# Performance work log

Hardware: AMD Instinct MI355X
Metric: run time of the kernel (lower is better)

The kernel has to match this reference:

```python
"""Two consecutive layers of a hybrid bidirectional trunk for a latent diffusion /
flow-matching generator with an un-noised context prefix.

Inputs:
  x      (BATCH, SEQ, D_MODEL)      noisy latent tokens (flattened grid, GRID_W columns)
  c      (BATCH, D_MODEL)           per-sample conditioning vector
  ctx    (BATCH, CTX_LEN, D_MODEL)  context tokens (plain sequence, no positions)
  c_ctx  (D_MODEL,)                 learned modulation vector used for context tokens
  all per-layer parameters are stacked on a leading DEPTH axis
Output:
  (BATCH, SEQ, D_MODEL) latent stream after DEPTH layers.

Each layer: half-step SwiGLU -> parallel gated token mixing (differential attention,
bidirectional Mamba-2 SSD, bidirectional S5) -> half-step SwiGLU. Every sub-layer is
adaLN-modulated (shift/scale/gate) and followed by a DeepNorm post-LayerNorm.
"""
import math
import jax
import jax.numpy as jnp
from jax import lax
import numpy as np

D_MODEL = 2048
BATCH = 4
SEQ = 4096
DEPTH = 2

GRID_W = 64
CTX_LEN = 256

DN_ALPHA = (2 * DEPTH) ** 0.25
DN_BETA = (8 * DEPTH) ** -0.25
N_SUB = 3
N_MOD = 3 * N_SUB
FFN_HALF = 0.5
D_FF = 5632
LN_EPS = 1e-5
RMS_EPS = 1e-6

BRANCH_W = D_MODEL // 2
N_BRANCH = 3

ATT_DH = 64
ATT_DV = 2 * ATT_DH
ATT_HEADS = BRANCH_W // ATT_DV
ATT_QK_W = ATT_HEADS * 2 * ATT_DH
ATT_BLOCK = 128
ROPE_BASE = 10000.0
ROPE_FREQS = ATT_DH // 4
LAMBDA_INIT_BASE = 0.8
LAMBDA_INIT_SPAN = 0.6
LAMBDA_INIT_RATE = 0.3

SSD_P = 64
SSD_HEADS = BRANCH_W // SSD_P
SSD_GROUPS = 4
SSD_HPG = SSD_HEADS // SSD_GROUPS
SSD_N = 128
SSD_CONV = 5
SSD_CHUNK = 128
SSD_INNER = SSD_HEADS * SSD_P
SSD_BC_W = SSD_GROUPS * SSD_N
SSD_XBC_W = SSD_INNER + 2 * SSD_BC_W
SSD_NORM_GROUP = SSD_INNER // SSD_GROUPS

S5_CH = BRANCH_W
S5_GROUP_CH = 16
S5_GROUPS = S5_CH // S5_GROUP_CH
S5_N = 64

IN_SPLITS = (ATT_QK_W, ATT_QK_W, ATT_HEADS * ATT_DV, SSD_INNER, SSD_XBC_W,
             2 * SSD_HEADS, S5_CH, N_BRANCH * D_MODEL)
IN_COLS = sum(IN_SPLITS)


def split_cols(t, sizes):
    cuts = [int(v) for v in np.cumsum(sizes)[:-1]]
    return jnp.split(t, cuts, axis=-1)


def flip_time(t, direction):
    return jnp.flip(t, axis=1) if direction else t


def layer_norm(t, g, b):
    tf = t.astype(jnp.float32)
    mu = jnp.mean(tf, axis=-1, keepdims=True)
    var = jnp.mean(jnp.square(tf - mu), axis=-1, keepdims=True)
    return ((tf - mu) * lax.rsqrt(var + LN_EPS) * g + b).astype(t.dtype)


def rms_norm(t, w):
    tf = t.astype(jnp.float32)
    return (tf * lax.rsqrt(jnp.mean(jnp.square(tf), axis=-1, keepdims=True) + RMS_EPS) * w).astype(t.dtype)


def swiglu(h, w1, w3, w2):
    return (jax.nn.silu(h @ w1) * (h @ w3)) @ w2


def adaln(m, j):
    return m[..., 3 * j, :], m[..., 3 * j + 1, :], m[..., 3 * j + 2, :]


def modulate(t, shift, scale):
    return t * (1.0 + scale) + shift


def post_norm(t, update, g, b):
    return layer_norm(DN_ALPHA * t + update, g, b)


def half_ffn(t, m, j, w1, w3, w2, g, b):
    shift, scale, gate = adaln(m, j)
    return post_norm(t, FFN_HALF * gate * swiglu(modulate(t, shift, scale), w1, w3, w2), g, b)


def axial_rope_tables(seq_len):
    rows = seq_len // GRID_W
    row = jnp.repeat(jnp.arange(rows), GRID_W)
    col = jnp.tile(jnp.arange(GRID_W), rows)
    inv = ROPE_BASE ** (-jnp.arange(ROPE_FREQS, dtype=jnp.float32) / ROPE_FREQS)
    ang = jnp.stack([row[:, None] * inv, col[:, None] * inv], axis=1)
    return jnp.cos(ang), jnp.sin(ang)


def apply_axial_rope(t, cos, sin):
    tr = t.astype(jnp.float32).reshape(*t.shape[:-1], 2, 2, ROPE_FREQS)
    t1, t2 = tr[..., 0, :], tr[..., 1, :]
    cs, sn = cos[:, None, None], sin[:, None, None]
    out = jnp.stack([t1 * cs - t2 * sn, t2 * cs + t1 * sn], axis=-2)
    return out.reshape(t.shape).astype(t.dtype)


def diff_attention(q, k, v, qc, kc, vc, lam_vec, subln_w, lam_init):
    bsz, seq = q.shape[:2]
    cos, sin = axial_rope_tables(seq)
    q = apply_axial_rope(q, cos, sin)
    k = apply_axial_rope(k, cos, sin)
    lv = lam_vec.astype(jnp.float32)
    lam = jnp.exp(jnp.sum(lv[0] * lv[1])) - jnp.exp(jnp.sum(lv[2] * lv[3])) + lam_init
    k_all = jnp.concatenate([kc, k], axis=1)
    v_all = jnp.concatenate([vc, v], axis=1)

    def attend(qb, kk, vv):
        s = jnp.einsum('bqhjd,bkhjd->bhjqk', qb, kk, preferred_element_type=jnp.float32) * (ATT_DH ** -0.5)
        p = jax.nn.softmax(s, axis=-1)
        a = p[:, :, 0] - lam * p[:, :, 1]
        return jnp.einsum('bhqk,bkhe->bqhe', a.astype(vv.dtype), vv)

    n_blk = seq // ATT_BLOCK
    q_blocks = q.reshape(bsz, n_blk, ATT_BLOCK, ATT_HEADS, 2, ATT_DH).swapaxes(0, 1)
    o = lax.map(lambda qb: attend(qb, k_all, v_all), q_blocks)
    o = o.swapaxes(0, 1).reshape(bsz, seq, ATT_HEADS, ATT_DV)
    oc = attend(qc, kc, vc)

    def heads_out(t):
        return (rms_norm(t, subln_w) * (1.0 - lam_init)).reshape(*t.shape[:2], ATT_HEADS * ATT_DV)

    return heads_out(o), heads_out(oc)


def dwconv_centred(u, w, b):
    out = lax.conv_general_dilated(
        u, w[:, None, :].astype(u.dtype), window_strides=(1,),
        padding=((SSD_CONV // 2, SSD_CONV // 2),),
        dimension_numbers=('NWC', 'WIO', 'NWC'), feature_group_count=u.shape[-1])
    return out + b.astype(u.dtype)


def ssd_chunked(xs, dt, a, bm, cm, h0):
    """xs (B,T,G,E,P), dt (B,T,G,E) f32, a (G,E), bm/cm (B,T,G,N), h0 (B,G,E,P,N).
    h_t = exp(dt_t a) h_{t-1} + dt_t B_t x_t ;  y_t = C_t h_t.  Returns y (B,T,G,E,P), h_T."""
    bsz, T, G, E, P = xs.shape
    N = bm.shape[-1]
    L = SSD_CHUNK
    nc = T // L
    f32 = jnp.float32
    xdt = (xs.astype(f32) * dt[..., None]).reshape(bsz, nc, L, G, E, P)
    bc = bm.astype(f32).reshape(bsz, nc, L, G, N)
    cc = cm.astype(f32).reshape(bsz, nc, L, G, N)
    da = (dt * a).reshape(bsz, nc, L, G, E).transpose(0, 1, 3, 4, 2)
    da_cs = jnp.cumsum(da, axis=-1)
    seg = da_cs[..., :, None] - da_cs[..., None, :]
    lower = jnp.tril(jnp.ones((L, L), dtype=bool))
    decay = jnp.where(lower, jnp.exp(jnp.where(lower, seg, 0.0)), 0.0)
    cb = jnp.einsum('bclgn,bcsgn->bcgls', cc, bc)
    y_diag = jnp.einsum('bcgels,bcsgep->bclgep', cb[:, :, :, None] * decay, xdt)
    to_end = jnp.exp(da_cs[..., -1:] - da_cs).transpose(0, 1, 4, 2, 3)
    states = jnp.einsum('bclgn,bclgep->bcgepn', bc, xdt * to_end[..., None])
    chunk_decay = jnp.exp(da_cs[..., -1])

    def carry_step(h, inp):
        dec, st = inp
        return h * dec[..., None, None] + st, h

    h_last, h_prev = lax.scan(carry_step, h0.astype(f32),
                              (chunk_decay.swapaxes(0, 1), states.swapaxes(0, 1)))
    h_prev = h_prev.swapaxes(0, 1)
    from_start = jnp.exp(da_cs).transpose(0, 1, 4, 2, 3)[..., None]
    y_off = jnp.einsum('bclgn,bcgepn->bclgep', cc, h_prev) * from_start
    return (y_diag + y_off).reshape(bsz, T, G, E, P), h_last


def mamba2_mixer(z, xbc, dt, zc, xbcc, dtc, conv_w, conv_b, a_log, dt_bias, d_skip, norm_w):
    f32 = jnp.float32
    a = -jnp.exp(a_log.astype(f32)).reshape(2, SSD_GROUPS, SSD_HPG)
    dsk = d_skip.astype(f32).reshape(SSD_GROUPS, SSD_HPG, 1)

    def prep(xbc_t, dt_t):
        bsz, T = xbc_t.shape[:2]
        xbc_t = jax.nn.silu(dwconv_centred(xbc_t, conv_w, conv_b))
        xs, bm, cm = split_cols(xbc_t, (SSD_INNER, SSD_BC_W, SSD_BC_W))
        xs = xs.reshape(bsz, T, SSD_GROUPS, SSD_HPG, SSD_P)
        bm = bm.reshape(bsz, T, SSD_GROUPS, SSD_N)
        cm = cm.reshape(bsz, T, SSD_GROUPS, SSD_N)
        dts = jax.nn.softplus(dt_t.astype(f32).reshape(bsz, T, 2, SSD_GROUPS, SSD_HPG)
                              + dt_bias.astype(f32).reshape(2, SSD_GROUPS, SSD_HPG))
        return xs, bm, cm, dts

    xs, bm, cm, dts = prep(xbc, dt)
    xsc, bmc, cmc, dtsc = prep(xbcc, dtc)
    y = xs.astype(f32) * dsk
    yc = xsc.astype(f32) * dsk
    h0 = jnp.zeros((xs.shape[0], SSD_GROUPS, SSD_HPG, SSD_P, SSD_N), f32)
    for direction in range(2):
        fl = lambda t: flip_time(t, direction)
        y_c, h_c = ssd_chunked(fl(xsc), fl(dtsc[:, :, direction]), a[direction], fl(bmc), fl(cmc), h0)
        y_l, _ = ssd_chunked(fl(xs), fl(dts[:, :, direction]), a[direction], fl(bm), fl(cm), h_c)
        yc = yc + fl(y_c)
        y = y + fl(y_l)

    def gate_norm(y_t, z_t):
        bsz, T = z_t.shape[:2]
        gated = y_t.reshape(bsz, T, SSD_INNER) * jax.nn.silu(z_t.astype(f32))
        normed = rms_norm(gated.reshape(bsz, T, SSD_GROUPS, SSD_NORM_GROUP),
                          norm_w.reshape(SSD_GROUPS, SSD_NORM_GROUP))
        return normed.reshape(bsz, T, SSD_INNER).astype(z_t.dtype)

    return gate_norm(y, z), gate_norm(yc, zc)


def complex_affine_combine(e1, e2):
    a1r, a1i, b1r, b1i = e1
    a2r, a2i, b2r, b2i = e2
    return (a1r * a2r - a1i * a2i, a1r * a2i + a1i * a2r,
            a2r * b1r - a2i * b1i + b2r, a2r * b1i + a2i * b1r + b2i)


def s5_scan(u, lam_re, lam_im, log_step, b_re, b_im, c_re, c_im, h0_re, h0_im):
    """u (B,T,G,16) f32; lam (G,N); log_step (G,); b (G,N,16); c (G,16,N); h0 (B,G,N).
    Returns Re(C h_t) (B,T,G,16) and the final complex state."""
    T = u.shape[1]
    step = jnp.exp(log_step)[:, None]
    mag = jnp.exp(lam_re * step)
    ang = lam_im * step
    ab_re, ab_im = mag * jnp.cos(ang), mag * jnp.sin(ang)
    den = lam_re * lam_re + lam_im * lam_im
    k_re = ((ab_re - 1.0) * lam_re + ab_im * lam_im) / den
    k_im = (ab_im * lam_re - (ab_re - 1.0) * lam_im) / den
    bb_re = k_re[..., None] * b_re - k_im[..., None] * b_im
    bb_im = k_re[..., None] * b_im + k_im[..., None] * b_re
    bu_re = jnp.einsum('btgh,gnh->btgn', u, bb_re)
    bu_im = jnp.einsum('btgh,gnh->btgn', u, bb_im)
    a_re = jnp.broadcast_to(ab_re, (1, T) + ab_re.shape)
    a_im = jnp.broadcast_to(ab_im, (1, T) + ab_im.shape)
    p_re, p_im, h_re, h_im = lax.associative_scan(
        complex_affine_combine, (a_re, a_im, bu_re, bu_im), axis=1)
    h_re, h_im = (h_re + p_re * h0_re[:, None] - p_im * h0_im[:, None],
                  h_im + p_re * h0_im[:, None] + p_im * h0_re[:, None])
    y = jnp.einsum('btgn,ghn->btgh', h_re, c_re) - jnp.einsum('btgn,ghn->btgh', h_im, c_im)
    return y, h_re[:, -1], h_im[:, -1]


def s5_mixer(u, uc, lam_re, lam_im, log_step, b_re, b_im, c_re, c_im, d_skip, glu_w, glu_b):
    f32 = jnp.float32
    grp = lambda t: t.astype(f32).reshape(*t.shape[:2], S5_GROUPS, S5_GROUP_CH)
    ug, ucg = grp(u), grp(uc)
    dsk = d_skip.astype(f32).reshape(S5_GROUPS, S5_GROUP_CH)
    y, yc = ug * dsk, ucg * dsk
    zeros = jnp.zeros((u.shape[0], S5_GROUPS, S5_N), f32)
    for direction in range(2):
        fl = lambda t: flip_time(t, direction)
        prm = [t[direction].astype(f32) for t in (lam_re, lam_im, log_step, b_re, b_im, c_re, c_im)]
        y_c, hc_re, hc_im = s5_scan(fl(ucg), *prm, zeros, zeros)
        y_l, _, _ = s5_scan(fl(ug), *prm, hc_re, hc_im)
        yc = yc + fl(y_c)
        y = y + fl(y_l)

    def glu(t):
        t = jax.nn.gelu(t.reshape(*t.shape[:2], S5_CH))
        return (t * jax.nn.sigmoid(t @ glu_w + glu_b)).astype(u.dtype)

    return glu(y), glu(yc)


def token_mixer(h, hc, w_in, att_lam, att_subln, lam_init, conv_w, conv_b, a_log, dt_bias,
                ssd_d, ssd_norm, lam_re, lam_im, log_step, b_re, b_im, c_re, c_im,
                s5_d, glu_w, glu_b, w_branch, w_out):
    q, k, v, z, xbc, dt, u, g = split_cols(h @ w_in, IN_SPLITS)
    qc, kc, vc, zc, xbcc, dtc, uc, gc = split_cols(hc @ w_in, IN_SPLITS)
    qk_heads = lambda t: t.reshape(*t.shape[:2], ATT_HEADS, 2, ATT_DH)
    v_heads = lambda t: t.reshape(*t.shape[:2], ATT_HEADS, ATT_DV)
    o_att, oc_att = diff_attention(qk_heads(q), qk_heads(k), v_heads(v),
                                   qk_heads(qc), qk_heads(kc), v_heads(vc),
                                   att_lam, att_subln, lam_init)
    o_ssd, oc_ssd = mamba2_mixer(z, xbc, dt, zc, xbcc, dtc, conv_w, conv_b, a_log, dt_bias, ssd_d, ssd_norm)
    o_s5, oc_s5 = s5_mixer(u, uc, lam_re, lam_im, log_step, b_re, b_im, c_re, c_im, s5_d, glu_w, glu_b)

    def merge(branches, gate_logits):
        br = jnp.stack([t.astype(gate_logits.dtype) for t in branches], axis=-2)
        gates = jax.nn.sigmoid(gate_logits.reshape(*gate_logits.shape[:-1], N_BRANCH, D_MODEL))
        mixed = jnp.sum(gates * jnp.einsum('btjc,jcd->btjd', br, w_branch), axis=-2)
        return mixed @ w_out

    return merge((o_att, o_ssd, o_s5), g), merge((oc_att, oc_ssd, oc_s5), gc)


def setup_inputs(seed: int = 0) -> dict:
    key = jax.random.key(seed)
    keys = jax.random.split(key, 40)
    kit = iter(range(40))
    f32 = jnp.float32
    L, D = DEPTH, D_MODEL

    def nrm(shape, scale):
        return jax.random.normal(keys[next(kit)], shape, f32) * scale

    def unif(shape, lo, hi):
        return jax.random.uniform(keys[next(kit)], shape, f32, lo, hi)

    x = nrm((BATCH, SEQ, D), 1.0)
    c = nrm((BATCH, D), 1.0)
    ctx = nrm((BATCH, CTX_LEN, D), 1.0)
    c_ctx = nrm((D,), 1.0)
    w_mod = nrm((L, D, N_MOD * D), D ** -0.5)
    b_mod = nrm((L, N_MOD * D), 0.01)
    ln_g = 1.0 + nrm((L, N_SUB, D), 0.02)
    ln_b = nrm((L, N_SUB, D), 0.02)
    ffn_w1 = nrm((L, 2, D, D_FF), D ** -0.5)
    ffn_w3 = nrm((L, 2, D, D_FF), D ** -0.5)
    ffn_w2 = nrm((L, 2, D_FF, D), DN_BETA * D_FF ** -0.5)
    w_in = nrm((L, D, IN_COLS), D ** -0.5)
    att_lam = nrm((L, 4, ATT_DH), 0.1)
    att_subln = 1.0 + nrm((L, ATT_DV), 0.02)
    ssd_conv_w = nrm((L, SSD_CONV, SSD_XBC_W), SSD_CONV ** -0.5)
    ssd_conv_b = nrm((L, SSD_XBC_W), 0.01)
    ssd_a_log = jnp.log(unif((L, 2, SSD_HEADS), 1.0, 16.0))
    dt0 = jnp.exp(unif((L, 2, SSD_HEADS), math.log(1e-3), math.log(1e-1)))
    ssd_dt_bias = dt0 + jnp.log(-jnp.expm1(-dt0))
    ssd_d = 1.0 + nrm((L, SSD_HEADS), 0.02)
    ssd_norm = 1.0 + nrm((L, SSD_INNER), 0.02)
    s5_lam_re = -0.5 * jnp.exp(nrm((L, 2, S5_GROUPS, S5_N), 0.02))
    s5_lam_im = math.pi * jnp.arange(S5_N, dtype=f32) + nrm((L, 2, S5_GROUPS, S5_N), 0.01)
    s5_log_step = unif((L, 2, S5_GROUPS), math.log(1e-3), math.log(1e-1))
    s5_b_re = nrm((L, 2, S5_GROUPS, S5_N, S5_GROUP_CH), (2 * S5_GROUP_CH) ** -0.5)
    s5_b_im = nrm((L, 2, S5_GROUPS, S5_N, S5_GROUP_CH), (2 * S5_GROUP_CH) ** -0.5)
    s5_c_re = nrm((L, 2, S5_GROUPS, S5_GROUP_CH, S5_N), S5_N ** -0.5)
    s5_c_im = nrm((L, 2, S5_GROUPS, S5_GROUP_CH, S5_N), S5_N ** -0.5)
    s5_d = nrm((L, S5_CH), 1.0)
    s5_glu_w = nrm((L, S5_CH, S5_CH), S5_CH ** -0.5)
    s5_glu_b = nrm((L, S5_CH), 0.01)
    w_branch = nrm((L, N_BRANCH, BRANCH_W, D), DN_BETA * BRANCH_W ** -0.5)
    w_out = nrm((L, D, D), DN_BETA * D ** -0.5)
    return {"x": x, "c": c, "ctx": ctx, "c_ctx": c_ctx, "w_mod": w_mod, "b_mod": b_mod,
            "ln_g": ln_g, "ln_b": ln_b, "ffn_w1": ffn_w1, "ffn_w3": ffn_w3, "ffn_w2": ffn_w2,
            "w_in": w_in, "att_lam": att_lam, "att_subln": att_subln,
            "ssd_conv_w": ssd_conv_w, "ssd_conv_b": ssd_conv_b, "ssd_a_log": ssd_a_log,
            "ssd_dt_bias": ssd_dt_bias, "ssd_d": ssd_d, "ssd_norm": ssd_norm,
            "s5_lam_re": s5_lam_re, "s5_lam_im": s5_lam_im, "s5_log_step": s5_log_step,
            "s5_b_re": s5_b_re, "s5_b_im": s5_b_im, "s5_c_re": s5_c_re, "s5_c_im": s5_c_im,
            "s5_d": s5_d, "s5_glu_w": s5_glu_w, "s5_glu_b": s5_glu_b,
            "w_branch": w_branch, "w_out": w_out}


def reference(x, c, ctx, c_ctx, w_mod, b_mod, ln_g, ln_b, ffn_w1, ffn_w3, ffn_w2, w_in,
              att_lam, att_subln, ssd_conv_w, ssd_conv_b, ssd_a_log, ssd_dt_bias, ssd_d, ssd_norm,
              s5_lam_re, s5_lam_im, s5_log_step, s5_b_re, s5_b_im, s5_c_re, s5_c_im,
              s5_d, s5_glu_w, s5_glu_b, w_branch, w_out):
    h, hc = x, ctx
    for i in range(DEPTH):
        mod = (jax.nn.silu(c) @ w_mod[i] + b_mod[i]).reshape(c.shape[0], 1, N_MOD, D_MODEL)
        mod_c = (jax.nn.silu(c_ctx) @ w_mod[i] + b_mod[i]).reshape(N_MOD, D_MODEL)
        lam_init = LAMBDA_INIT_BASE - LAMBDA_INIT_SPAN * math.exp(-LAMBDA_INIT_RATE * i)
        h = half_ffn(h, mod, 0, ffn_w1[i, 0], ffn_w3[i, 0], ffn_w2[i, 0], ln_g[i, 0], ln_b[i, 0])
        hc = half_ffn(hc, mod_c, 0, ffn_w1[i, 0], ffn_w3[i, 0], ffn_w2[i, 0], ln_g[i, 0], ln_b[i, 0])
        sh, sc, gt = adaln(mod, 1)
        shc, scc, gtc = adaln(mod_c, 1)
        y, yc = token_mixer(modulate(h, sh, sc), modulate(hc, shc, scc), w_in[i],
                            att_lam[i], att_subln[i], lam_init,
                            ssd_conv_w[i], ssd_conv_b[i], ssd_a_log[i], ssd_dt_bias[i], ssd_d[i], ssd_norm[i],
                            s5_lam_re[i], s5_lam_im[i], s5_log_step[i], s5_b_re[i], s5_b_im[i],
                            s5_c_re[i], s5_c_im[i], s5_d[i], s5_glu_w[i], s5_glu_b[i],
                            w_branch[i], w_out[i])
        h = post_norm(h, gt * y, ln_g[i, 1], ln_b[i, 1])
        h = half_ffn(h, mod, 2, ffn_w1[i, 1], ffn_w3[i, 1], ffn_w2[i, 1], ln_g[i, 2], ln_b[i, 2])
        if i + 1 < DEPTH:
            hc = post_norm(hc, gtc * yc, ln_g[i, 1], ln_b[i, 1])
            hc = half_ffn(hc, mod_c, 2, ffn_w1[i, 1], ffn_w3[i, 1], ffn_w2[i, 1], ln_g[i, 2], ln_b[i, 2])
    return h
```

## Files before the change

### kernel.hip

```cpp
#include <hip/hip_runtime.h>
#include <hip/hip_bf16.h>
#include <cstdio>
#include <cstdint>
#include <cmath>

#ifndef MK_PER_PHASE
#define MK_PER_PHASE 0
#endif

#define LAS __attribute__((address_space(3)))
#define GAS __attribute__((address_space(1)))
typedef unsigned short bf16_t;
typedef short bf16x8 __attribute__((ext_vector_type(8)));
typedef float f32x4 __attribute__((ext_vector_type(4)));
typedef float f32x2 __attribute__((ext_vector_type(2)));
typedef float f32x16 __attribute__((ext_vector_type(16)));
typedef unsigned u32x4 __attribute__((ext_vector_type(4)));
typedef unsigned u32x2 __attribute__((ext_vector_type(2)));
typedef short s16x4 __attribute__((ext_vector_type(4)));

constexpr int NB = 4, SEQ = 4096, CTX = 256, RB = SEQ + CTX  , R = NB * RB  , NPAN = R / 256  , PPB = RB / 256  ;
constexpr int D = 2048, DFF = 5632, N13 = 2 * DFF, NMOD = 9 * D  ;
constexpr int LDP = 13312;
constexpr int NIN = 13568;
constexpr int PQ = 0, PK = 1024, PV = 2048, PZ = 3072, PX = 4096, PU = 6144, PG = 7168;
constexpr float DN_ALPHA = 1.41421356237309515f;
constexpr float LN_EPS = 1e-5f, RMS_EPS = 1e-6f;
constexpr float QSCALE = 0.125f * 1.4426950408889634f;

constexpr size_t MiB = 1u << 20;
constexpr size_t WS_CTL = 0, CTL_ZERO_BYTES = 1 * MiB;
constexpr size_t WS_MOD = 1 * MiB;
constexpr size_t WS_ROPE = 2 * MiB;
constexpr size_t WS_STATS = 2 * MiB + 65536;
constexpr size_t WS_IDENT = 2 * MiB + 262144;
constexpr size_t WS_MODP = 3 * MiB;
constexpr size_t WS_DT = 15 * MiB;
constexpr size_t WS_H = 18 * MiB;
constexpr size_t WS_HC = WS_H + 68 * MiB;
constexpr size_t WS_HM = 154 * MiB;
constexpr size_t WS_PROJ = 222 * MiB;
constexpr size_t WS_O = 664 * MiB;
constexpr size_t WS_YD = 732 * MiB;
constexpr size_t WS_YS = 800 * MiB;
constexpr size_t WS_W = 868 * MiB;
constexpr size_t W_13 = 0, W_2 = 88 * MiB, W_IN = 132 * MiB, W_B = 185 * MiB, W_O = 197 * MiB, W_GLU = 205 * MiB;
constexpr size_t WS_S5ST = 1075 * MiB;
constexpr size_t WS_S5H = 1143 * MiB;
constexpr size_t WS_S5M = 1183 * MiB;
constexpr size_t WS_S5A = 1207 * MiB;
constexpr size_t WS_END = 1208 * MiB;
constexpr int S5M = 1088;
constexpr int CW_BAR = 4096;

__device__ __forceinline__ unsigned cvt_pk_bf16(float lo, float hi) { unsigned r; asm volatile("v_cvt_pk_bf16_f32 %0, %1, %2" : "=v"(r) : "v"(lo), "v"(hi)); return r; }
__device__ __forceinline__ float bflo(unsigned u) { return __uint_as_float(u << 16); }
__device__ __forceinline__ float bfhi(unsigned u) { return __uint_as_float(u & 0xffff0000u); }
__device__ __forceinline__ float bf1(bf16_t h) { return __uint_as_float((unsigned)h << 16); }
typedef _Float16 h16x2 __attribute__((ext_vector_type(2)));
typedef _Float16 h16x4 __attribute__((ext_vector_type(4)));
__device__ __forceinline__ f32x4 ld_h4(const _Float16* p) { const h16x4 h = *(const h16x4*)p; return (f32x4){(float)h[0], (float)h[1], (float)h[2], (float)h[3]}; }
__device__ __forceinline__ void st_h4(_Float16* p, f32x4 v) { h16x4 h; h[0] = (_Float16)v[0]; h[1] = (_Float16)v[1]; h[2] = (_Float16)v[2]; h[3] = (_Float16)v[3]; *(h16x4*)p = h; }
__device__ __forceinline__ float sigmoidf_(float x) { return __builtin_amdgcn_rcpf(1.0f + __builtin_amdgcn_exp2f(-1.4426950408889634f * x)); }
__device__ __forceinline__ float siluf_(float x) { return x * sigmoidf_(x); }
__device__ __forceinline__ int lane_now() { int l; asm volatile("v_mbcnt_lo_u32_b32 %0, -1, 0\n\tv_mbcnt_hi_u32_b32 %0, -1, %0" : "=v"(l)); return l; }
__device__ __forceinline__ float shx(float v, int m, int lane) { return __int_as_float(__builtin_amdgcn_ds_bpermute((lane ^ m) << 2, __float_as_int(v))); }
__device__ __forceinline__ float wave_sum(float v, int lane) {
#pragma unroll
    for (int o = 1; o < 64; o <<= 1) v += shx(v, o, lane);
    return v;
}
#define LDS_WAIT() asm volatile("s_waitcnt lgkmcnt(0)" ::: "memory")
#define VM_WAIT() asm volatile("s_waitcnt vmcnt(0)" ::: "memory")

namespace pg8 {
constexpr int BM = 256, BK = 64, HALF = 128, HTB = HALF * BK * 2, STAGE_BYTES = 8 * HTB, NXCD = 8, WGM = 8, PPB_ = 17;
__host__ __device__ __forceinline__ int lds_byte(int r, int c) { const int st = (r >> 4) * 2 + (c >> 5), rr = r & 15, cc = c & 31, ob = rr * 64 + cc * 2; return st * 1024 + (ob ^ (((ob >> 9) & 1) << 5)); }
__host__ __device__ __forceinline__ void stage_rc(int b, int& R_, int& C_) { const int st = b / 1024, sb = b % 1024, swz = sb ^ (((sb >> 9) & 1) << 5); R_ = (st >> 1) * 16 + swz / 64; C_ = (st & 1) * 32 + (swz % 64) / 2; }

struct Unit { int pm, pn, aux, kt; const char* a; const char* b; };
struct Gemm { int lda, ldb, K; };

__device__ __forceinline__ void xcd_remap(int L, int nM, int nN, int& pm, int& pn) {
    const int nwg = nM * nN; int wgid = L;
    { const int q = nwg / NXCD, r = nwg % NXCD, xcd = wgid % NXCD, off = wgid / NXCD; wgid = (xcd < r ? xcd * (q + 1) : r * (q + 1) + (xcd - r) * q) + off; }
    const int nig = WGM * nN, gid = wgid / nig, fm = gid * WGM, gsz = (nM - fm) < WGM ? (nM - fm) : WGM;
    pm = fm + ((wgid % nig) % gsz); pn = (wgid % nig) / gsz;
}
struct StaticOrder {
    int nM, nN, nwg, G, c, kt, latonly, nctx; const char* A; const char* B; size_t tA, tB;
    __device__ __forceinline__ void init(int nM_, int nN_, int G_, int c_, const void* A_, int lda, const void* B_, int ldb, int K, int latonly_ = 0, int nctx_ = 0) { nM = nM_; nN = nN_; nwg = nM * nN; G = G_; c = c_; kt = K / BK; latonly = latonly_; nctx = nctx_;
        A = (const char*)A_; B = (const char*)B_; tA = (size_t)BM * lda * 2; tB = (size_t)BM * ldb * 2; }
    __device__ __forceinline__ bool next(int i, Unit& u) const {
        const long L = (long)i * G + c;
        if (L < nwg) { xcd_remap((int)L, nM, nN, u.pm, u.pn); if (latonly) u.pm += (u.pm >> 4) + 1; u.aux = 0; u.kt = kt; u.a = A + (size_t)u.pm * tA; u.b = B + (size_t)u.pn * tB; return true; }
        const int x = (int)(L - nwg); if (x >= nctx) return false;
        const int q = x & 3, t2 = x >> 2; u.pm = PPB_ * (t2 / nN); u.pn = t2 % nN; u.aux = 1; u.kt = kt >> 2;
        u.a = A + (size_t)u.pm * tA + (size_t)q * (kt >> 2) * BK * 2; u.b = B + (size_t)u.pn * tB + (size_t)q * (kt >> 2) * BK * 2; return true;
    }
};
template <class Epi, class Sched, int AMODE = 0, bool HOOK = false>
__device__ __forceinline__ void gemm_phase(LAS unsigned char* lds, const Gemm g, const Sched& S, const Epi& E, const int tid) {
    const int wid = __builtin_amdgcn_readfirstlane(tid >> 6), lane = tid & 63, wr = wid >> 2, wc = wid & 3, fr = lane & 15, fq = lane >> 4;
    unsigned voffA[2], voffB[2];
#pragma unroll
    for (int i = 0; i < 2; ++i) { int R_, C_; stage_rc(tid * 16 + i * 8192, R_, C_);
        voffA[i] = (AMODE == 1) ? (unsigned)((R_ * 16 + (C_ >> 4)) * LDP + (C_ & 15)) * 2u : (unsigned)(R_ * g.lda + C_) * 2u; voffB[i] = (unsigned)(R_ * g.ldb + C_) * 2u; }
    const size_t kstep = (size_t)(BK * 2), kstepA = (AMODE == 1) ? (size_t)(4 * LDP * 2) : kstep;
    const size_t hstepA = (AMODE == 1) ? (size_t)HALF * 16 * LDP * 2 : (size_t)HALF * g.lda * 2, hstepB = (size_t)HALF * g.ldb * 2;
    const unsigned ldsw = (unsigned)wid * 1024u;
    const int aoff = lds_byte(wr * 64 + fr, fq * 8), boff = lds_byte(wc * 32 + fr, fq * 8);
#define PG8_SA(b, h) (((b) * 2 + (h)) * HTB)
#define PG8_SB(b, h) ((4 + (b) * 2 + (h)) * HTB)
#define PG8_STAGE(bufoff, gbase, voff) do { _Pragma("unroll") for (int _i = 0; _i < 2; ++_i) \
        __builtin_amdgcn_global_load_lds((const unsigned*)((const char*)(gbase) + (voff)[_i]), (LAS unsigned*)(lds + (bufoff) + ldsw + _i * 8192), 16, 0, 0); } while (0)
#define PG8_LDA(dst, b, h) do { _Pragma("unroll") for (int m = 0; m < 4; ++m) _Pragma("unroll") for (int k = 0; k < 2; ++k) dst[m][k] = *(const LAS bf16x8*)(lds + PG8_SA(b, h) + aoff + m * 2048 + k * 1024); } while (0)
#define PG8_LDB(dst, b, h) do { _Pragma("unroll") for (int n = 0; n < 2; ++n) _Pragma("unroll") for (int k = 0; k < 2; ++k) dst[n][k] = *(const LAS bf16x8*)(lds + PG8_SB(b, h) + boff + n * 2048 + k * 1024); } while (0)
#define PG8_MMA(ai, bj, At, Bt) do { __builtin_amdgcn_s_setprio(1); _Pragma("unroll") for (int m = 0; m < 4; ++m) _Pragma("unroll") for (int n = 0; n < 2; ++n) _Pragma("unroll") for (int k = 0; k < 2; ++k) \
        acc[ai][bj][m][n] = __builtin_amdgcn_mfma_f32_16x16x32_bf16(Bt[n][k], At[m][k], acc[ai][bj][m][n], 0, 0, 0); __builtin_amdgcn_s_setprio(0); } while (0)
#define PG8_WAIT_V(n) asm volatile("s_waitcnt vmcnt(" #n ")" ::: "memory")
#define PG8_WAIT_L(n) asm volatile("s_waitcnt lgkmcnt(" #n ")" ::: "memory")
#define PG8_BAR __builtin_amdgcn_s_barrier()
#define PG8_SCHED __builtin_amdgcn_sched_barrier(0)
    Unit cur, nxt; int ui = 0;
    if (!S.next(0, cur)) return;
    f32x4 acc[2][2][4][2];
#pragma unroll
    for (int a = 0; a < 2; ++a)
#pragma unroll
        for (int b = 0; b < 2; ++b)
#pragma unroll
            for (int m = 0; m < 4; ++m)
#pragma unroll
                for (int n = 0; n < 2; ++n) acc[a][b][m][n] = (f32x4){0.f, 0.f, 0.f, 0.f};
    bf16x8 At[4][2], B0[2][2], B1[2][2];
    const char* cA = cur.a; const char* cB = cur.b;
    PG8_STAGE(PG8_SB(0, 0), cB, voffB); PG8_STAGE(PG8_SB(0, 1), cB + hstepB, voffB); PG8_STAGE(PG8_SA(0, 0), cA, voffA); PG8_STAGE(PG8_SA(0, 1), cA + hstepA, voffA);
    if (wr == 1) PG8_BAR;
    PG8_WAIT_V(2); PG8_BAR;
    PG8_STAGE(PG8_SB(1, 0), cB + kstep, voffB); PG8_STAGE(PG8_SA(1, 0), cA + kstepA, voffA); PG8_STAGE(PG8_SB(1, 1), cB + hstepB + kstep, voffB);
    PG8_WAIT_V(6); PG8_BAR;
    for (;;) {
        const bool has_next = S.next(ui + 1, nxt);
        const char* nA = has_next ? nxt.a : cA; const char* nB = has_next ? nxt.b : cB;
        const int nt = cur.kt;
        for (int t = 0; t < nt; t += 2) {
            const bool last = (t == nt - 2);
            if constexpr (HOOK) { if (t == 16 || t == 32) E.mid(acc, cur, t >> 4, wr, wc); }
            const char* a1 = cA + (size_t)(t + 1) * kstepA;
            const char* a2 = last ? nA : cA + (size_t)(t + 2) * kstepA; const char* b2 = last ? nB : cB + (size_t)(t + 2) * kstep;
            const char* a3 = a2 + kstepA; const char* b3 = b2 + kstep;
            PG8_LDB(B0, 0, 0); PG8_LDB(B1, 0, 1); PG8_SCHED; PG8_LDA(At, 0, 0); PG8_STAGE(PG8_SA(1, 1), a1 + hstepA, voffA);
            PG8_WAIT_V(8); PG8_WAIT_L(0); PG8_BAR; PG8_MMA(0, 0, At, B0); PG8_MMA(0, 1, At, B1); PG8_BAR; PG8_SCHED;
            PG8_LDA(At, 0, 1); PG8_STAGE(PG8_SB(0, 0), b2, voffB); PG8_STAGE(PG8_SB(0, 1), b2 + hstepB, voffB); PG8_STAGE(PG8_SA(0, 0), a2, voffA);
            PG8_WAIT_V(8); PG8_WAIT_L(0); PG8_BAR; PG8_MMA(1, 0, At, B0); PG8_MMA(1, 1, At, B1); PG8_BAR; PG8_SCHED;
            PG8_LDB(B0, 1, 0); PG8_LDB(B1, 1, 1); PG8_SCHED; PG8_LDA(At, 1, 0); PG8_STAGE(PG8_SA(0, 1), a2 + hstepA, voffA);
            PG8_WAIT_V(8); PG8_WAIT_L(0); PG8_BAR; PG8_MMA(0, 0, At, B0); PG8_MMA(0, 1, At, B1); PG8_BAR; PG8_SCHED;
            PG8_LDA(At, 1, 1); PG8_STAGE(PG8_SB(1, 0), b3, voffB); PG8_STAGE(PG8_SB(1, 1), b3 + hstepB, voffB); PG8_STAGE(PG8_SA(1, 0), a3, voffA);
            PG8_WAIT_V(8); PG8_WAIT_L(0); PG8_BAR; PG8_MMA(1, 0, At, B0); PG8_MMA(1, 1, At, B1); PG8_BAR; PG8_SCHED;
        }
        if (wr == 0) PG8_BAR;
        E(acc, cur, wr, wc, fr, fq);
        if (!has_next) break;
#pragma unroll
        for (int a = 0; a < 2; ++a)
#pragma unroll
            for (int b = 0; b < 2; ++b)
#pragma unroll
                for (int m = 0; m < 4; ++m)
#pragma unroll
                    for (int n = 0; n < 2; ++n) acc[a][b][m][n] = (f32x4){0.f, 0.f, 0.f, 0.f};
        cur = nxt; cA = nA; cB = nB; ++ui;
        if (wr == 1) PG8_BAR;
    }
    PG8_WAIT_V(0);
    PG8_BAR;
#undef PG8_SA
#undef PG8_SB
#undef PG8_STAGE
#undef PG8_LDA
#undef PG8_LDB
#undef PG8_MMA
#undef PG8_WAIT_V
#undef PG8_WAIT_L
#undef PG8_BAR
#undef PG8_SCHED
}
}

struct EpiSwiGLU {
    bf16_t* O;
    __device__ __forceinline__ void operator()(const f32x4 (&acc)[2][2][4][2], const pg8::Unit& u, int wr, int wc, int, int) const { const int ln_ = lane_now(); const int fr = ln_ & 15, fq = ln_ >> 4;
        const int row0 = u.pm * 256 + wr * 64 + fr, hc0 = u.pn * 128 + wc * 16 + 4 * fq;
#pragma unroll
        for (int ai = 0; ai < 2; ++ai)
#pragma unroll
            for (int m = 0; m < 4; ++m) { bf16_t* rowp = O + (size_t)(row0 + ai * 128 + m * 16) * DFF + hc0;
#pragma unroll
                for (int bj = 0; bj < 2; ++bj) { const f32x4 a = acc[ai][bj][m][0], b = acc[ai][bj][m][1];
                    u32x2 w; w.x = cvt_pk_bf16(siluf_(a[0]) * b[0], siluf_(a[1]) * b[1]); w.y = cvt_pk_bf16(siluf_(a[2]) * b[2], siluf_(a[3]) * b[3]);
                    *(u32x2*)(rowp + bj * 64) = w; } }
    }
};
struct EpiResid {
    _Float16* H; float* HC; const float* gate; const float* lng; const float* lnb; const float* stats;
    __device__ __forceinline__ void operator()(const f32x4 (&acc)[2][2][4][2], const pg8::Unit& u, int wr, int wc, int, int) const { const int ln_ = lane_now(); const int fr = ln_ & 15, fq = ln_ >> 4;
        const int pp = u.pm % PPB, mi = (pp == 0) ? 4 : (u.pm / PPB);
        const int rl0 = wr * 64 + fr, col0 = u.pn * 256 + wc * 32 + 4 * fq;
        if (u.aux) {
            float* hc = HC + (size_t)(u.pm / PPB) * 256 * D;
#pragma unroll
            for (int bj = 0; bj < 2; ++bj)
#pragma unroll
                for (int n = 0; n < 2; ++n) { const f32x4 gv = *(const f32x4*)(gate + (size_t)mi * NMOD + col0 + bj * 128 + n * 16);
#pragma unroll
                    for (int ai = 0; ai < 2; ++ai)
#pragma unroll
                        for (int m = 0; m < 4; ++m) { float* p = hc + (size_t)(rl0 + ai * 128 + m * 16) * D + col0 + bj * 128 + n * 16; const f32x4 v = gv * acc[ai][bj][m][n];
                            unsafeAtomicAdd(p, v[0]); unsafeAtomicAdd(p + 1, v[1]); unsafeAtomicAdd(p + 2, v[2]); unsafeAtomicAdd(p + 3, v[3]); } }
            return;
        }
#pragma unroll
        for (int bj = 0; bj < 2; ++bj)
#pragma unroll
            for (int n = 0; n < 2; ++n) { const int c = col0 + bj * 128 + n * 16; const f32x4 gv = *(const f32x4*)(gate + (size_t)mi * NMOD + c);
                const f32x4 g4 = *(const f32x4*)(lng + c) * DN_ALPHA, b4 = *(const f32x4*)(lnb + c) * DN_ALPHA;
#pragma unroll
                for (int ai = 0; ai < 2; ++ai)
#pragma unroll
                    for (int m = 0; m < 4; ++m) { const size_t row = (size_t)(u.pm * 256 + rl0 + ai * 128 + m * 16); _Float16* p = H + row * D + c; const f32x4 t = ld_h4(p);
                        const f32x2 st = *(const f32x2*)(stats + row * 2);
                        st_h4(p, (t - st.x) * st.y * g4 + b4 + gv * acc[ai][bj][m][n]); } }
    }
};
struct EpiProj {
    bf16_t* P; float* DT; const float* rc; const float* rs;
    __device__ __forceinline__ void operator()(const f32x4 (&acc)[2][2][4][2], const pg8::Unit& u, int wr, int wc, int, int) const { const int ln_ = lane_now(); const int fr = ln_ & 15, fq = ln_ >> 4;
        const int pp = u.pm % PPB; const int row0 = u.pm * 256 + wr * 64 + fr;
        const int pn = u.pn;
        if (pn == 52) {
            if (wc == 0) {
#pragma unroll
                for (int ai = 0; ai < 2; ++ai)
#pragma unroll
                    for (int m = 0; m < 4; ++m)
#pragma unroll
                        for (int n = 0; n < 2; ++n) *(f32x4*)(DT + (size_t)(row0 + ai * 128 + m * 16) * 32 + n * 16 + 4 * fq) = acc[ai][0][m][n];
            }
            return;
        }
        const int col0 = pn * 256 + wc * 32 + 4 * fq;
        const int mode = (pn < 8) ? ((pp != 0) ? 1 : 0) : ((pn >= 12 && pn < 16) ? 2 : (pn >= 28 ? 3 : 0));
        const float sc = (pn < 4) ? QSCALE : 1.0f;
#pragma unroll
        for (int ai = 0; ai < 2; ++ai)
#pragma unroll
            for (int m = 0; m < 4; ++m) { const int rl = ai * 128 + wr * 64 + m * 16 + fr; bf16_t* rowp = P + (size_t)(u.pm * 256 + rl) * LDP + col0;
                f32x4 cs = (f32x4){1.f, 1.f, 1.f, 1.f}, sn = (f32x4){0.f, 0.f, 0.f, 0.f};
                if (mode == 1) { const int t = (pp - 1) * 256 + rl; const int pos = (wc & 1) ? (t & 63) : (t >> 6); cs = *(const f32x4*)(rc + pos * 16 + 4 * fq); sn = *(const f32x4*)(rs + pos * 16 + 4 * fq); }
#pragma unroll
                for (int bj = 0; bj < 2; ++bj) { f32x4 v0 = acc[ai][bj][m][0], v1 = acc[ai][bj][m][1];
                    if (mode == 1) { const f32x4 o0 = v0 * cs - v1 * sn, o1 = v1 * cs + v0 * sn; v0 = o0; v1 = o1; }
                    else if (mode == 2) {
#pragma unroll
                        for (int e = 0; e < 4; ++e) { v0[e] = siluf_(v0[e]); v1[e] = siluf_(v1[e]); } }
                    else if (mode == 3) {
#pragma unroll
                        for (int e = 0; e < 4; ++e) { v0[e] = sigmoidf_(v0[e]); v1[e] = sigmoidf_(v1[e]); } }
                    if (mode == 3) { unsigned char* gb = (unsigned char*)(P + (size_t)(u.pm * 256 + rl) * LDP + PG) + (col0 - PG) + bj * 128;
                        unsigned q0 = 0, q1 = 0;
#pragma unroll
                        for (int e = 0; e < 4; ++e) { q0 |= (unsigned)fmaxf(__builtin_rintf(v0[e] * 255.0f), 1.0f) << (8 * e); q1 |= (unsigned)fmaxf(__builtin_rintf(v1[e] * 255.0f), 1.0f) << (8 * e); }
                        *(unsigned*)gb = q0; *(unsigned*)(gb + 16) = q1; continue; }
                    v0 = v0 * sc; v1 = v1 * sc;
                    u32x2 w0, w1; w0.x = cvt_pk_bf16(v0[0], v0[1]); w0.y = cvt_pk_bf16(v0[2], v0[3]); w1.x = cvt_pk_bf16(v1[0], v1[1]); w1.y = cvt_pk_bf16(v1[2], v1[3]);
                    *(u32x2*)(rowp + bj * 128) = w0; *(u32x2*)(rowp + bj * 128 + 16) = w1; } }
    }
};
struct EpiGlu {
    bf16_t* P; const float* bias;
    __device__ __forceinline__ void operator()(const f32x4 (&acc)[2][2][4][2], const pg8::Unit& u, int wr, int wc, int, int) const { const int ln_ = lane_now(); const int fr = ln_ & 15, fq = ln_ >> 4;
        const int row0 = u.pm * 256 + wr * 64 + fr, col0 = u.pn * 256 + wc * 32 + 4 * fq;
#pragma unroll
        for (int ai = 0; ai < 2; ++ai)
#pragma unroll
            for (int m = 0; m < 4; ++m) { bf16_t* rowp = P + (size_t)(row0 + ai * 128 + m * 16) * LDP;
#pragma unroll
                for (int bj = 0; bj < 2; ++bj)
#pragma unroll
                    for (int n = 0; n < 2; ++n) { const int c = col0 + bj * 128 + n * 16; const f32x4 bv = *(const f32x4*)(bias + c); const u32x2 tv = *(const u32x2*)(rowp + PU + c);
                        const f32x4 a = acc[ai][bj][m][n] + bv; u32x2 w;
                        w.x = cvt_pk_bf16(bflo(tv.x) * sigmoidf_(a[0]), bfhi(tv.x) * sigmoidf_(a[1])); w.y = cvt_pk_bf16(bflo(tv.y) * sigmoidf_(a[2]), bfhi(tv.y) * sigmoidf_(a[3]));
                        *(u32x2*)(rowp + PK + c) = w; } }
    }
};
struct EpiMerge {
    const bf16_t* P; bf16_t* MIXB;
    static __device__ __forceinline__ int goff(int seg) { return (seg == 0 ? 0 : (seg == 1 ? 4096 : 2048)); }
    __device__ __forceinline__ void mid(f32x4 (&acc)[2][2][4][2], const pg8::Unit& u, int seg, int wr, int wc) const {
        const int ln_ = lane_now(); const int fr = ln_ & 15, fq = ln_ >> 4;
        const int row0 = u.pm * 256 + wr * 64 + fr, col0 = u.pn * 256 + wc * 32 + 4 * fq; const int gp = goff(seg - 1), gn = goff(seg);
#pragma unroll
        for (int ai = 0; ai < 2; ++ai) {
            unsigned a[4][2][2], b[4][2][2];
#pragma unroll
            for (int m = 0; m < 4; ++m) { const unsigned char* rp = (const unsigned char*)(P + (size_t)(row0 + ai * 128 + m * 16) * LDP + PG) + col0;
#pragma unroll
                for (int bj = 0; bj < 2; ++bj)
#pragma unroll
                    for (int n = 0; n < 2; ++n) { a[m][bj][n] = *(const unsigned*)(rp + gp + bj * 128 + n * 16); b[m][bj][n] = *(const unsigned*)(rp + gn + bj * 128 + n * 16); } }
            asm volatile("s_waitcnt vmcnt(0)" ::: "memory");
#pragma unroll
            for (int m = 0; m < 4; ++m)
#pragma unroll
                for (int bj = 0; bj < 2; ++bj)
#pragma unroll
                    for (int n = 0; n < 2; ++n) { f32x4 r;
#pragma unroll
                        for (int e = 0; e < 4; ++e) r[e] = (float)((a[m][bj][n] >> (8 * e)) & 255u) * __builtin_amdgcn_rcpf((float)((b[m][bj][n] >> (8 * e)) & 255u));
                        acc[ai][bj][m][n] = acc[ai][bj][m][n] * r; }
            asm volatile("" ::: "memory"); }
    }
    __device__ __forceinline__ void operator()(const f32x4 (&acc)[2][2][4][2], const pg8::Unit& u, int wr, int wc, int, int) const { const int ln_ = lane_now(); const int fr = ln_ & 15, fq = ln_ >> 4;
        const int row0 = u.pm * 256 + wr * 64 + fr, col0 = u.pn * 256 + wc * 32 + 4 * fq; const int gl = goff(2);
#pragma unroll
        for (int ai = 0; ai < 2; ++ai)
#pragma unroll
            for (int m = 0; m < 4; ++m) { const size_t row = (size_t)(row0 + ai * 128 + m * 16);
#pragma unroll
                for (int bj = 0; bj < 2; ++bj)
#pragma unroll
                    for (int n = 0; n < 2; ++n) { const int c = col0 + bj * 128 + n * 16; const unsigned gv = *(const unsigned*)((const unsigned char*)(P + row * LDP + PG) + gl + c);
                        f32x4 v = acc[ai][bj][m][n];
#pragma unroll
                        for (int e = 0; e < 4; ++e) v[e] *= (float)((gv >> (8 * e)) & 255u) * (1.0f / 255.0f);
                        u32x2 w; w.x = cvt_pk_bf16(v[0], v[1]); w.y = cvt_pk_bf16(v[2], v[3]); *(u32x2*)(MIXB + row * D + c) = w; } }
    }
};

struct S5AOrder {
    int G, c; const char* A; const char* B;
    __device__ __forceinline__ bool next(int i, pg8::Unit& u) const {
        const int idx = i * G + c; if (idx >= 640) return false;
        const int g = idx / 10, r = idx - 10 * g, nt = r / 5, mt = r - 5 * nt;
        u.pm = mt; u.pn = nt; u.aux = g; u.kt = 4; u.a = A + (size_t)(16 * g) * 2 + (size_t)mt * 256 * 16 * LDP * 2; u.b = B + (size_t)(g * 512 + nt * 256) * 256 * 2; return true;
    }
};
struct EpiS5A {
    bf16_t* YL; float* ST;
    __device__ __forceinline__ void operator()(const f32x4 (&acc)[2][2][4][2], const pg8::Unit& u, int wr, int wc, int, int) const { const int ln_ = lane_now(); const int fr = ln_ & 15, fq = ln_ >> 4;
        const int g = u.aux;
#pragma unroll
        for (int ai = 0; ai < 2; ++ai)
#pragma unroll
            for (int m = 0; m < 4; ++m) { const int mr = u.pm * 256 + ai * 128 + wr * 64 + m * 16 + fr; if (mr < S5M) {
#pragma unroll
                for (int bj = 0; bj < 2; ++bj)
#pragma unroll
                    for (int n = 0; n < 2; ++n) { const f32x4 v = acc[ai][bj][m][n];
                        if (u.pn == 0) { const int rho = 8 * bj + 2 * wc + n; u32x2 w; w.x = cvt_pk_bf16(v[0], v[1]); w.y = cvt_pk_bf16(v[2], v[3]); *(u32x2*)(YL + (size_t)(16 * mr + rho) * 1024 + 16 * g + 4 * fq) = w; }
                        else *(f32x4*)(ST + ((size_t)g * S5M + mr) * 256 + bj * 128 + wc * 32 + n * 16 + 4 * fq) = v; } } }
    }
};
struct S5COrder {
    int G, c; const char* A; const char* B;
    __device__ __forceinline__ bool next(int i, pg8::Unit& u) const {
        const int idx = i * G + c; if (idx >= 320) return false;
        const int g = idx / 5, mt = idx - 5 * g;
        u.pm = mt; u.pn = 0; u.aux = g; u.kt = 4; u.a = A + ((size_t)g * 1280 + mt * 256) * 256 * 2; u.b = B + (size_t)g * 256 * 256 * 2; return true;
    }
};
struct EpiS5C {
    const bf16_t* YL; bf16_t* P;
    __device__ __forceinline__ void operator()(const f32x4 (&acc)[2][2][4][2], const pg8::Unit& u, int wr, int wc, int, int) const { const int ln_ = lane_now(); const int fr = ln_ & 15, fq = ln_ >> 4;
        const int g = u.aux;
#pragma unroll
        for (int ai = 0; ai < 2; ++ai)
#pragma unroll
            for (int m = 0; m < 4; ++m) { const int mr = u.pm * 256 + ai * 128 + wr * 64 + m * 16 + fr; if (mr < S5M) {
#pragma unroll
                for (int bj = 0; bj < 2; ++bj)
#pragma unroll
                    for (int n = 0; n < 2; ++n) { const int rho = 8 * bj + 2 * wc + n; const size_t row = (size_t)(16 * mr + rho);
                        const u32x2 yl = *(const u32x2*)(YL + row * 1024 + 16 * g + 4 * fq); f32x4 v = acc[ai][bj][m][n];
                        v[0] += bflo(yl.x); v[1] += bfhi(yl.x); v[2] += bflo(yl.y); v[3] += bfhi(yl.y);
#pragma unroll
                        for (int e = 0; e < 4; ++e) { const float x = v[e]; const float inner = 0.7978845608028654f * (x + 0.044715f * x * x * x); const float th = 1.0f - 2.0f * __builtin_amdgcn_rcpf(1.0f + __builtin_amdgcn_exp2f(2.8853900817779268f * inner)); v[e] = 0.5f * x * (1.0f + th); }
                        u32x2 w; w.x = cvt_pk_bf16(v[0], v[1]); w.y = cvt_pk_bf16(v[2], v[3]); *(u32x2*)(P + row * LDP + PU + 16 * g + 4 * fq) = w; } } }
    }
};

namespace attn128 {
using bf16 = __hip_bfloat16;
constexpr int NW = 8, QBLK = 32, KVBLK = 64, LDQ = LDP, LDK = LDP, LDO = 1024;
constexpr size_t SHM_V = KVBLK * 128 * 2, SHM_K = KVBLK * 64 * 2, SHM_ATTN = 2 * SHM_V + 2 * SHM_K + NW * 64 * 4;
constexpr float THRL = 11.5f;
#define A128_KSWZ(row, colB) ((row) * 128 + ((colB) ^ (((row) & 7) << 4)))
#define A128_SBAR() __builtin_amdgcn_sched_barrier(0)
__device__ __forceinline__ int crow(int r, int hi) { return (r & 3) + 8 * (r >> 2) + 4 * hi; }
__device__ __forceinline__ void partialSM(f32x16& p0, f32x16& p1, float& m_reg, float& mn, float& alpha) {
  float pmax = p0[0];
#pragma unroll
  for (int r = 1; r < 16; ++r) pmax = fmaxf(pmax, p0[r]);
#pragma unroll
  for (int r = 0; r < 16; ++r) pmax = fmaxf(pmax, p1[r]);
  { auto rr = __builtin_amdgcn_permlane32_swap(__float_as_uint(pmax), __float_as_uint(pmax), false, false); pmax = fmaxf(__uint_as_float(rr[0]), __uint_as_float(rr[1])); }
  if (__builtin_expect(__all(pmax - m_reg <= THRL), 1)) { mn = m_reg; alpha = 1.f; }
  else { mn = fmaxf(m_reg, pmax); alpha = __builtin_amdgcn_exp2f(m_reg - mn); m_reg = mn; }
#pragma unroll
  for (int r = 0; r < 16; ++r) { p0[r] = p0[r] - mn; p1[r] = p1[r] - mn; }
#pragma unroll
  for (int r = 0; r < 16; ++r) p0[r] = __builtin_amdgcn_exp2f(p0[r]);
}
__device__ __forceinline__ void finishSM(f32x16& p0, f32x16& p1, float alpha, float& l_reg, bf16x8& pa0, bf16x8& pa1, bf16x8& pa2, bf16x8& pa3) {
#pragma unroll
  for (int r = 0; r < 16; ++r) p1[r] = __builtin_amdgcn_exp2f(p1[r]);
  float ps = 0;
#pragma unroll
  for (int r = 0; r < 16; ++r) ps += p0[r];
#pragma unroll
  for (int r = 0; r < 16; ++r) ps += p1[r];
  { auto rr = __builtin_amdgcn_permlane32_swap(__float_as_uint(ps), __float_as_uint(ps), false, false); ps = __uint_as_float(rr[0]) + __uint_as_float(rr[1]); }
  l_reg = l_reg * alpha + ps;
#define A128_PK4(P, BASE, OUT) do { unsigned a0 = cvt_pk_bf16(P[BASE + 0], P[BASE + 1]), a1 = cvt_pk_bf16(P[BASE + 2], P[BASE + 3]);   \
    unsigned b0 = cvt_pk_bf16(P[BASE + 4], P[BASE + 5]), b1 = cvt_pk_bf16(P[BASE + 6], P[BASE + 7]);                              \
    auto r0 = __builtin_amdgcn_permlane32_swap(a0, b0, false, false); auto r1 = __builtin_amdgcn_permlane32_swap(a1, b1, false, false); \
    u32x4 w = {r0[0], r1[0], r0[1], r1[1]}; OUT = __builtin_bit_cast(bf16x8, w); } while (0)
  A128_PK4(p0, 0, pa0); A128_PK4(p0, 8, pa1); A128_PK4(p1, 0, pa2); A128_PK4(p1, 8, pa3);
#undef A128_PK4
}
__device__ __forceinline__ void qkt(f32x16& p0, f32x16& p1, const char* Ks, const bf16x8* qr, int r32, int hi) {
#pragma unroll
  for (int i = 0; i < 16; ++i) { p0[i] = 0.f; p1[i] = 0.f; }
#pragma unroll
  for (int d0 = 0; d0 < 4; ++d0) { const int cb = (d0 * 16 + hi * 8) * 2;
    const bf16x8 b0 = *reinterpret_cast<const bf16x8*>(Ks + A128_KSWZ(r32, cb));
    const bf16x8 b1 = *reinterpret_cast<const bf16x8*>(Ks + A128_KSWZ(32 + r32, cb));
    p0 = __builtin_amdgcn_mfma_f32_32x32x16_bf16(b0, qr[d0], p0, 0, 0, 0);
    p1 = __builtin_amdgcn_mfma_f32_32x32x16_bf16(b1, qr[d0], p1, 0, 0, 0); }
}
__device__ __forceinline__ int v_st(int k, int c) { const int kk = (k & ~0xC) | ((k & 4) << 1) | ((k & 8) >> 1); return ((kk >> 3) * 4 + (c >> 5)) * 512 + ((kk & 7) * 32 + (c & 31)) * 2; }
__device__ __forceinline__ int v_rd_base(int lane) { return ((lane & 3) << 3) | (((lane >> 2) & 3) << 6) | (((lane >> 4) & 1) << 5) | (((lane >> 5) & 1) << 8); }
constexpr int v_rd_off(int d0, int ks, int half) { return d0 * 512 + ks * 4096 + half * 2048; }
template <int OFF> __device__ __forceinline__ s16x4 tr_read(int vb) { s16x4 r; asm volatile("ds_read_b64_tr_b16 %0, %1 offset:%2" : "=&v"(r) : "v"(vb), "i"(OFF) : "memory"); return r; }
template <int D0> __device__ __forceinline__ void pv_one(f32x16& od, int vb, bf16x8 pa0, bf16x8 pa1, bf16x8 pa2, bf16x8 pa3) {
  const s16x4 l0 = tr_read<v_rd_off(D0, 0, 0)>(vb), h0 = tr_read<v_rd_off(D0, 0, 1)>(vb), l1 = tr_read<v_rd_off(D0, 1, 0)>(vb), h1 = tr_read<v_rd_off(D0, 1, 1)>(vb);
  const s16x4 l2 = tr_read<v_rd_off(D0, 2, 0)>(vb), h2 = tr_read<v_rd_off(D0, 2, 1)>(vb), l3 = tr_read<v_rd_off(D0, 3, 0)>(vb), h3 = tr_read<v_rd_off(D0, 3, 1)>(vb);
  asm volatile("s_waitcnt lgkmcnt(0)" ::: "memory"); A128_SBAR();
#define A128_PK(L, H) (bf16x8){L[0], L[1], L[2], L[3], H[0], H[1], H[2], H[3]}
  od = __builtin_amdgcn_mfma_f32_32x32x16_bf16(pa0, A128_PK(l0, h0), od, 0, 0, 0);
  od = __builtin_amdgcn_mfma_f32_32x32x16_bf16(pa1, A128_PK(l1, h1), od, 0, 0, 0);
  od = __builtin_amdgcn_mfma_f32_32x32x16_bf16(pa2, A128_PK(l2, h2), od, 0, 0, 0);
  od = __builtin_amdgcn_mfma_f32_32x32x16_bf16(pa3, A128_PK(l3, h3), od, 0, 0, 0);
#undef A128_PK
}
__device__ __forceinline__ void pv_d0(f32x16* o, int vb, bf16x8 pa0, bf16x8 pa1, bf16x8 pa2, bf16x8 pa3) {
  pv_one<0>(o[0], vb, pa0, pa1, pa2, pa3); pv_one<1>(o[1], vb, pa0, pa1, pa2, pa3); pv_one<2>(o[2], vb, pa0, pa1, pa2, pa3); pv_one<3>(o[3], vb, pa0, pa1, pa2, pa3);
}
__device__ __forceinline__ void unit(const bf16* __restrict__ Qb, const bf16* __restrict__ Kh, const bf16* __restrict__ Vh, bf16_t* __restrict__ Ob, int seq, char* lds, const int tid) {
  const int wid = __builtin_amdgcn_readfirstlane(tid >> 6), lane = tid & 63, r32 = lane & 31, hi = lane >> 5;
  char* V_lds = lds; char* K_lds = lds + 2 * SHM_V;
  float* ws = (float*)(lds + 2 * SHM_V + 2 * SHM_K) + wid * 64; float* li_l = ws; float* al_l = ws + 32;
  float m_reg = -1e30f, l_reg = 0; f32x16 o[4]; bf16x8 qr[4];
#pragma unroll
  for (int d = 0; d < 4; ++d)
#pragma unroll
    for (int r = 0; r < 16; ++r) o[d][r] = 0.f;
  const bf16* Qw = Qb + (long)(wid * QBLK + r32) * LDQ + hi * 8;
#pragma unroll
  for (int d0 = 0; d0 < 4; ++d0) qr[d0] = *reinterpret_cast<const bf16x8*>(Qw + d0 * 16);
  const int sr = tid >> 4, sc = (tid & 15) * 8, vst0 = v_st(sr, sc), vst1 = v_st(32 + sr, sc);
  const int kr = tid >> 3, kc = (tid & 7) * 8, kst = A128_KSWZ(kr, kc * 2);
  const int vb0 = (int)(uintptr_t)V_lds + v_rd_base(lane);
  struct { bf16x8 vs0, vs1, ks0; } sr_[2];
#define A128_SLOAD(i, k0) do { sr_[i].vs0 = *reinterpret_cast<const bf16x8*>(&Vh[(long)((k0) + sr) * LDK + sc]); sr_[i].vs1 = *reinterpret_cast<const bf16x8*>(&Vh[(long)((k0) + 32 + sr) * LDK + sc]); \
    sr_[i].ks0 = *reinterpret_cast<const bf16x8*>(&Kh[(long)((k0) + kr) * LDK + kc]); } while (0)
#define A128_SWRITE(b, i) do { *(bf16x8*)(V_lds + (b) * SHM_V + vst0) = sr_[i].vs0; *(bf16x8*)(V_lds + (b) * SHM_V + vst1) = sr_[i].vs1; *(bf16x8*)(K_lds + (b) * SHM_K + kst) = sr_[i].ks0; } while (0)
#define A128_SWAIT() asm volatile("s_waitcnt vmcnt(3)" ::: "memory")
#define A128_RESC(a) do { if (__any((a) < 1.f)) { if (hi == 0) al_l[r32] = (a); asm volatile("s_waitcnt lgkmcnt(0)" ::: "memory"); \
    _Pragma("unroll") for (int d = 0; d < 4; ++d) _Pragma("unroll") for (int r = 0; r < 16; ++r) o[d][r] *= al_l[crow(r, hi)]; } } while (0)
  f32x16 pA0, pA1, pB0, pB1; float mnA, mnB, alA, alB; bf16x8 pa0, pa1, pa2, pa3; const int NT = seq / KVBLK;
  A128_SLOAD(0, 0); asm volatile("s_waitcnt vmcnt(0)" ::: "memory"); A128_SWRITE(0, 0); __syncthreads();
  qkt(pA0, pA1, K_lds, qr, r32, hi); partialSM(pA0, pA1, m_reg, mnA, alA);
  A128_SLOAD(1, KVBLK); if (2 < NT) A128_SLOAD(0, 2 * KVBLK);
  A128_SWAIT(); A128_SWRITE(1, 1); __syncthreads();
  for (int j = 1; j + 1 < NT; j += 2) {
    A128_SBAR(); qkt(pB0, pB1, K_lds + SHM_K, qr, r32, hi);
    finishSM(pA0, pA1, alA, l_reg, pa0, pa1, pa2, pa3); A128_SBAR();
    A128_SLOAD(1, (j + 2) * KVBLK); A128_SBAR();
    pv_d0(o, vb0, pa0, pa1, pa2, pa3); partialSM(pB0, pB1, m_reg, mnB, alB);
    __syncthreads(); A128_SWAIT(); A128_SWRITE(0, 0);
    A128_RESC(alB); __syncthreads();
    A128_SBAR(); qkt(pA0, pA1, K_lds, qr, r32, hi);
    finishSM(pB0, pB1, alB, l_reg, pa0, pa1, pa2, pa3); A128_SBAR();
    if (j + 3 < NT) A128_SLOAD(0, (j + 3) * KVBLK); A128_SBAR();
    pv_d0(o, vb0 + (int)SHM_V, pa0, pa1, pa2, pa3); partialSM(pA0, pA1, m_reg, mnA, alA);
    __syncthreads(); A128_SWAIT(); A128_SWRITE(1, 1);
    A128_RESC(alA); __syncthreads();
  }
  A128_SBAR(); qkt(pB0, pB1, K_lds + SHM_K, qr, r32, hi);
  finishSM(pA0, pA1, alA, l_reg, pa0, pa1, pa2, pa3); A128_SBAR();
  pv_d0(o, vb0, pa0, pa1, pa2, pa3); partialSM(pB0, pB1, m_reg, mnB, alB);
  __syncthreads(); A128_RESC(alB);
  finishSM(pB0, pB1, alB, l_reg, pa0, pa1, pa2, pa3); A128_SBAR();
  pv_d0(o, vb0 + (int)SHM_V, pa0, pa1, pa2, pa3);
  if (hi == 0) li_l[r32] = l_reg; asm volatile("s_waitcnt lgkmcnt(0)" ::: "memory");
  float rli[16];
#pragma unroll
  for (int r = 0; r < 16; ++r) rli[r] = __builtin_amdgcn_rcpf(li_l[crow(r, hi)]);
  bf16_t* Ow = Ob + (long)(wid * QBLK) * LDO;
#pragma unroll
  for (int r = 0; r < 16; ++r) { const int orow = crow(r, hi);
#pragma unroll
    for (int d0 = 0; d0 < 4; ++d0) Ow[(long)orow * LDO + d0 * 32 + r32] = (bf16_t)(cvt_pk_bf16(o[d0][r] * rli[r], 0.f) & 0xffffu); }
  __syncthreads();
#undef A128_SLOAD
#undef A128_SWRITE
#undef A128_SWAIT
#undef A128_RESC
}
#undef A128_KSWZ
#undef A128_SBAR
}

#define XB_TMO      128
#define XB_XCNT(j)  (256  + 64 * (j))
#define XB_XSUB(j)  (1280 + 64 * (j))
#define XB_XGEN(j)  (2304 + 64 * (j))
#define XB_TOP      3328
#define XB_TOPGEN   3392
#define XCD_BAR_WORDS 3456
#define XB_SPIN_CAP (1u << 18)
__device__ __forceinline__ unsigned xb_ld(unsigned* p)              { return __hip_atomic_load(p, __ATOMIC_RELAXED, __HIP_MEMORY_SCOPE_AGENT); }
__device__ __forceinline__ unsigned xb_add(unsigned* p, unsigned v) { return __hip_atomic_fetch_add(p, v, __ATOMIC_RELAXED, __HIP_MEMORY_SCOPE_AGENT); }
__device__ __forceinline__ unsigned xb_xcc_id() { return (unsigned)__builtin_amdgcn_s_getreg((3 << 11) | 20) & 0xFu; }
#define XB_SPIN(cond, bar) do { unsigned _sp = 0; while (cond) { __builtin_amdgcn_s_sleep(1); \
    if ((++_sp & 255u) == 0u) { if (xb_ld(&(bar)[XB_TMO])) break; if (_sp > XB_SPIN_CAP) { atomicAdd(&(bar)[XB_TMO], 1u); break; } } } } while (0)
struct XcdBarrier { unsigned* bar; unsigned x; volatile LAS unsigned* st; };
__device__ __forceinline__ XcdBarrier xcd_barrier_post(unsigned* bar, volatile LAS unsigned* st) {
    XcdBarrier b; b.bar = bar; b.x = xb_xcc_id(); b.st = st;
    if (threadIdx.x == 0) (void)xb_add(&bar[XB_XCNT(b.x)], 1u);
    return b;
}
__device__ __forceinline__ void xcd_barrier_complete(unsigned* bar, unsigned x, unsigned& nloc, unsigned& nx) {
    const unsigned G = gridDim.x * gridDim.y * gridDim.z;
    unsigned sum, cnt, mine, sp = 0u;
    for (;;) {
        sum = 0u; cnt = 0u; mine = 0u;
#pragma unroll
        for (unsigned j = 0; j < 16; ++j) { const unsigned c = xb_ld(&bar[XB_XCNT(j)]); sum += c; cnt += (c > 0u) ? 1u : 0u; mine = (j == x) ? c : mine; }
        if (sum == G) break;
        __builtin_amdgcn_s_sleep(1);
        if ((++sp & 255u) == 0u) { if (xb_ld(&bar[XB_TMO])) break; if (sp > XB_SPIN_CAP) { atomicAdd(&bar[XB_TMO], 1u); break; } }
    }
    nloc = mine > 0u ? mine : 1u; nx = cnt > 0u ? cnt : 1u;
}
__device__ __forceinline__ void xcd_barrier(const XcdBarrier& b, const int tid) {
    asm volatile("s_waitcnt vmcnt(0)" ::: "memory");
    __syncthreads();
    if (tid == 0) {
        unsigned* bar = b.bar;
        __builtin_amdgcn_s_waitcnt(0);
        unsigned nloc = b.st[0], nx = b.st[1];
        if (nloc == 0u) { xcd_barrier_complete(bar, b.x, nloc, nx); b.st[0] = nloc; b.st[1] = nx; }
        const unsigned old = xb_add(&bar[XB_XSUB(b.x)], 1u);
        const unsigned gen = old / nloc;
        if (old + 1u == (gen + 1u) * nloc) {
            __builtin_amdgcn_fence(__ATOMIC_RELEASE, "agent");
            asm volatile("s_waitcnt vmcnt(0)" ::: "memory");
            const unsigned og = xb_add(&bar[XB_TOP], 1u);
            const unsigned tg = og / nx;
            if (og + 1u == (tg + 1u) * nx) xb_add(&bar[XB_TOPGEN], 1u);
            else XB_SPIN(xb_ld(&bar[XB_TOPGEN]) == tg, bar);
            __builtin_amdgcn_fence(__ATOMIC_ACQUIRE, "agent");
            xb_add(&bar[XB_XGEN(b.x)], 1u);
            asm volatile("s_waitcnt vmcnt(0)" ::: "memory");
        } else {
            XB_SPIN(xb_ld(&bar[XB_XGEN(b.x)]) == gen, bar);
            __builtin_amdgcn_fence(__ATOMIC_ACQUIRE, "agent");
            asm volatile("s_waitcnt vmcnt(0)" ::: "memory");
        }
    }
    __syncthreads();
}

constexpr int NWAVES = 8;
constexpr int RING_OFF = 0, RING_BYTES = 131072;
constexpr int LDSCTL_OFF = RING_BYTES, MISC_OFF = LDSCTL_OFF + 320;
constexpr int LDS_BYTES = 147456;
static_assert(attn128::SHM_ATTN <= (size_t)RING_BYTES, "attention scratch fits the ring");

struct Args { const float* in[32]; float* out; unsigned char* ws; int ph_lo, ph_hi; };
constexpr int INTAB_OFF = LDSCTL_OFF + 1024;
__device__ __forceinline__ const float* inptr(LAS unsigned char* lds, int i) {
    const unsigned long long v = ((const LAS unsigned long long*)(lds + INTAB_OFF))[i];
    const unsigned lo = __builtin_amdgcn_readfirstlane((unsigned)v), hi = __builtin_amdgcn_readfirstlane((unsigned)(v >> 32));
    return (const float*)(GAS const float*)(((unsigned long long)hi << 32) | lo);
}
#define INP(i) inptr(F.lds, (i))
struct Frame {
    LAS unsigned char* lds; int tid, lane, wave, vcu, G, gw, NGW;
    unsigned char* ws;
};
enum { I_X = 0, I_C, I_CTX, I_CCTX, I_WMOD, I_BMOD, I_LNG, I_LNB, I_W1, I_W3, I_W2, I_WIN, I_ALAM, I_ASUB, I_CONVW, I_CONVB, I_ALOG, I_DTB, I_SSDD, I_SSDN,
       I_LRE, I_LIM, I_LSTEP, I_BRE, I_BIM, I_CRE, I_CIM, I_S5D, I_GLUW, I_GLUB, I_WBR, I_WOUT };

__device__ __forceinline__ void transpose_item64(const float* srcA, const float* srcB, int ldn, bool ffn, bf16_t* dst, int ldk, LAS bf16_t* scr  , int lane) {
    const int q = lane & 15, kr = lane >> 4; const bool isB = q >= 8; const int c = (q & 7) * 4; const float* src = isB ? srcB : srcA;
    f32x4 v[16];
#pragma unroll
    for (int i = 0; i < 16; ++i) v[i] = src ? *(const f32x4*)(src + (size_t)(4 * i + kr) * ldn + c) : (f32x4){0.f, 0.f, 0.f, 0.f};
    const int drow = ffn ? (32 * (c >> 4) + (c & 15) + (isB ? 16 : 0)) : (c + (isB ? 32 : 0));
#pragma unroll
    for (int i = 0; i < 16; ++i) { const int k = 4 * i + kr; const unsigned p01 = cvt_pk_bf16(v[i][0], v[i][1]), p23 = cvt_pk_bf16(v[i][2], v[i][3]);
        scr[(drow + 0) * 72 + k] = (bf16_t)(p01 & 0xffffu); scr[(drow + 1) * 72 + k] = (bf16_t)(p01 >> 16); scr[(drow + 2) * 72 + k] = (bf16_t)(p23 & 0xffffu); scr[(drow + 3) * 72 + k] = (bf16_t)(p23 >> 16); }
    LDS_WAIT(); asm volatile("" ::: "memory");
    const int c8 = lane & 7;
#pragma unroll
    for (int jj = 0; jj < 8; ++jj) { const int n = (lane >> 3) + 8 * jj; *(u32x4*)(dst + (size_t)n * ldk + 8 * c8) = *(const LAS u32x4*)(scr + n * 72 + 8 * c8); }
    LDS_WAIT(); asm volatile("" ::: "memory");
}
__device__ __forceinline__ void convert_layer_weights(const Args& A_, Frame& F, int l) {
    LAS bf16_t* scr = (LAS bf16_t*)(F.lds + RING_OFF + F.wave * 16384);
    unsigned char* W = F.ws + WS_W;
    constexpr int I13 = 32 * 176, I2 = 88 * 32, IIN = 32 * 212, IB = 16 * 32, IO = 32 * 32, IG = 16 * 16;
    constexpr int NIT = 2 * I13 + 2 * I2 + IIN + 3 * IB + IO + IG;
    for (int it = F.gw; it < NIT; it += F.NGW) {
        int r = it;
        if (r < 2 * I13) { const int f = r / I13; r -= f * I13; const int kb = r / 176, nb = r % 176;
            const float* w1 = INP(I_W1) + ((size_t)(l * 2 + f) * D + 64 * kb) * DFF + 32 * nb; const float* w3 = INP(I_W3) + ((size_t)(l * 2 + f) * D + 64 * kb) * DFF + 32 * nb;
            transpose_item64(w1, w3, DFF, true, (bf16_t*)(W + W_13) + ((size_t)f * N13 + 64 * nb) * D + 64 * kb, D, scr, F.lane); continue; }
        r -= 2 * I13;
        if (r < 2 * I2) { const int f = r / I2; r -= f * I2; const int kb = r / 32, nb = r % 32;
            const float* w2 = INP(I_W2) + ((size_t)(l * 2 + f) * DFF + 64 * kb) * D + 64 * nb;
            transpose_item64(w2, w2 + 32, D, false, (bf16_t*)(W + W_2) + ((size_t)f * D + 64 * nb) * DFF + 64 * kb, DFF, scr, F.lane); continue; }
        r -= 2 * I2;
        if (r < IIN) { const int kb = r / 212, nb = r % 212; const int n0 = 64 * nb; const float* wb = INP(I_WIN) + ((size_t)l * D + 64 * kb) * 13344;
            const float* sa = nullptr; const float* sb = nullptr;
            if (n0 < 6144) { sa = wb + n0; sb = sa + 32; } else if (n0 < 13312) { sa = wb + n0 + 32; sb = sa + 32; } else if (n0 == 13312) { sa = wb + 6144; }
            transpose_item64(sa, sb, 13344, false, (bf16_t*)(W + W_IN) + (size_t)n0 * D + 64 * kb, D, scr, F.lane); continue; }
        r -= IIN;
        if (r < 3 * IB) { const int jb = r / IB; r -= jb * IB; const int kb = r / 32, nb = r % 32;
            const float* w = INP(I_WBR) + ((size_t)(l * 3 + jb) * 1024 + 64 * kb) * D + 64 * nb;
            const int sp = (jb == 0) ? 0 : (jb == 1 ? 2 : 1); transpose_item64(w, w + 32, D, false, (bf16_t*)(W + W_B) + (size_t)(64 * nb) * 3072 + sp * 1024 + 64 * kb, 3072, scr, F.lane); continue; }
        r -= 3 * IB;
        if (r < IO) { const int kb = r / 32, nb = r % 32; const float* w = INP(I_WOUT) + ((size_t)l * D + 64 * kb) * D + 64 * nb;
            transpose_item64(w, w + 32, D, false, (bf16_t*)(W + W_O) + (size_t)(64 * nb) * D + 64 * kb, D, scr, F.lane); continue; }
        r -= IO;
        { const int kb = r / 16, nb = r % 16; const float* w = INP(I_GLUW) + ((size_t)l * 1024 + 64 * kb) * 1024 + 64 * nb;
            transpose_item64(w, w + 32, 1024, false, (bf16_t*)(W + W_GLU) + (size_t)(64 * nb) * 1024 + 64 * kb, 1024, scr, F.lane); }
    }
}
__device__ __forceinline__ void mod_partials(const Args& A_, Frame& F) {
    float* MODw = (float*)(F.ws + WS_MOD);
    for (int it = F.gw; it < 2 * 72 * 16; it += F.NGW) {
        const int l = it / (72 * 16), r = it % (72 * 16), ks = r / 72, cg = r % 72;
        const int col = cg * 256 + F.lane * 4; const float* w = INP(I_WMOD) + ((size_t)l * D + ks * 128) * NMOD + col;
        f32x4 a0 = {0.f, 0.f, 0.f, 0.f}, a1 = a0, a2 = a0, a3 = a0, a4 = a0;
        const float* c = INP(I_C) + ks * 128; const float* cc = INP(I_CCTX) + ks * 128;
#pragma unroll 16
        for (int k = 0; k < 128; ++k) { const f32x4 wv = *(const f32x4*)(w + (size_t)k * NMOD);
            a0 += wv * siluf_(c[k]); a1 += wv * siluf_(c[D + k]); a2 += wv * siluf_(c[2 * D + k]); a3 += wv * siluf_(c[3 * D + k]); a4 += wv * siluf_(cc[k]); }
        const int r9 = col / D; const float sc = (r9 == 2 || r9 == 8) ? 0.5f : 1.0f;
        if (ks == 0) { const f32x4 bv = *(const f32x4*)(INP(I_BMOD) + (size_t)l * NMOD + col); a0 += bv; a1 += bv; a2 += bv; a3 += bv; a4 += bv; }
        float* o = MODw + (size_t)l * 5 * NMOD + col;
#pragma unroll
        for (int e = 0; e < 4; ++e) { unsafeAtomicAdd(o + e, a0[e] * sc); unsafeAtomicAdd(o + NMOD + e, a1[e] * sc); unsafeAtomicAdd(o + 2 * NMOD + e, a2[e] * sc); unsafeAtomicAdd(o + 3 * NMOD + e, a3[e] * sc); unsafeAtomicAdd(o + 4 * NMOD + e, a4[e] * sc); }
    }
}
__device__ __forceinline__ void ln_pass(Frame& F, bool do_ln, const float* lng, const float* lnb, const float* modnext  , float* out, const float* xin = nullptr, const float* cin = nullptr) {
    _Float16* H = (_Float16*)(F.ws + WS_H); float* HC = (float*)(F.ws + WS_HC); bf16_t* HM = (bf16_t*)(F.ws + WS_HM); float* ST = (float*)(F.ws + WS_STATS);
    for (int row = F.gw; row < R; row += F.NGW) {
        const int b = row / RB, rr = row % RB; const bool isctx = rr < CTX; const int mi = isctx ? 4 : b;
        float* hc = HC + ((size_t)b * CTX + rr) * D; _Float16* hr = H + (size_t)row * D;
        f32x4 v[8]; float s = 0.f;
        if (xin) { const float* src = isctx ? cin + ((size_t)b * CTX + rr) * D : xin + ((size_t)b * SEQ + (rr - CTX)) * D;
#pragma unroll
            for (int i = 0; i < 8; ++i) v[i] = *(const f32x4*)(src + 256 * i + 4 * F.lane);
        } else if (isctx) {
#pragma unroll
            for (int i = 0; i < 8; ++i) v[i] = *(const f32x4*)(hc + 256 * i + 4 * F.lane);
        } else {
#pragma unroll
            for (int i = 0; i < 8; ++i) v[i] = ld_h4(hr + 256 * i + 4 * F.lane);
        }
#pragma unroll
        for (int i = 0; i < 8; ++i) s += (v[i][0] + v[i][1]) + (v[i][2] + v[i][3]);
        if (do_ln) {
            const float mean = wave_sum(s, F.lane) * (1.f / D); float s2 = 0.f;
#pragma unroll
            for (int i = 0; i < 8; ++i) { v[i] = v[i] - mean; s2 += (v[i][0] * v[i][0] + v[i][1] * v[i][1]) + (v[i][2] * v[i][2] + v[i][3] * v[i][3]); }
            const float rstd = 1.0f / sqrtf(wave_sum(s2, F.lane) * (1.f / D) + LN_EPS);
            if (!isctx && F.lane == 0) *(f32x2*)(ST + (size_t)row * 2) = (f32x2){mean, rstd};
#pragma unroll
            for (int i = 0; i < 8; ++i) { const f32x4 g = *(const f32x4*)(lng + 256 * i + 4 * F.lane), bb = *(const f32x4*)(lnb + 256 * i + 4 * F.lane); v[i] = v[i] * rstd * g + bb; if (isctx) *(f32x4*)(hc + 256 * i + 4 * F.lane) = v[i] * DN_ALPHA; }
        } else if (isctx) {
#pragma unroll
            for (int i = 0; i < 8; ++i) *(f32x4*)(hc + 256 * i + 4 * F.lane) = v[i] * DN_ALPHA;
        } else {
#pragma unroll
            for (int i = 0; i < 8; ++i) st_h4(hr + 256 * i + 4 * F.lane, v[i]);
            if (F.lane == 0) *(f32x2*)(ST + (size_t)row * 2) = (f32x2){0.f, 1.f};
        }
        if (modnext) {
            const float* sh = modnext + (size_t)mi * NMOD; const float* sc = sh + D;
#pragma unroll
            for (int i = 0; i < 8; ++i) { const f32x4 a = *(const f32x4*)(sh + 256 * i + 4 * F.lane), c = *(const f32x4*)(sc + 256 * i + 4 * F.lane); const f32x4 m = v[i] * (c + 1.0f) + a;
                u32x2 w; w.x = cvt_pk_bf16(m[0], m[1]); w.y = cvt_pk_bf16(m[2], m[3]); *(u32x2*)(HM + (size_t)row * D + 256 * i + 4 * F.lane) = w; }
        }
        if (out && !isctx) { float* orow = out + ((size_t)b * SEQ + (rr - CTX)) * D;
#pragma unroll
            for (int i = 0; i < 8; ++i) *(f32x4*)(orow + 256 * i + 4 * F.lane) = v[i]; }
    }
}

__device__ __forceinline__ void dt_tile(Frame& F, int l, int tile) {
    const bf16_t* A = (const bf16_t*)(F.ws + WS_HM) + (size_t)tile * 32 * D; const bf16_t* Bt = (const bf16_t*)(F.ws + WS_W + W_IN) + (size_t)13312 * D; float* DT = (float*)(F.ws + WS_DT);
    const int r = F.lane & 31, h = F.lane >> 5;
    f32x16 acc;
#pragma unroll
    for (int i = 0; i < 16; ++i) acc[i] = 0.f;
    const bf16_t* ap = A + (size_t)r * D + 8 * h; const bf16_t* bp = Bt + (size_t)r * D + 8 * h;
    for (int k0 = 0; k0 < 128; k0 += 16) {
        bf16x8 af[16], bfv[16];
#pragma unroll
        for (int e = 0; e < 16; ++e) { af[e] = *(const bf16x8*)(ap + 16 * (k0 + e)); bfv[e] = *(const bf16x8*)(bp + 16 * (k0 + e)); }
#pragma unroll
        for (int e = 0; e < 16; ++e) acc = __builtin_amdgcn_mfma_f32_32x32x16_bf16(af[e], bfv[e], acc, 0, 0, 0);
    }
    const float bias = INP(I_DTB)[l * 32 + r];
#pragma unroll
    for (int rg = 0; rg < 16; ++rg) { const int row = tile * 32 + (rg & 3) + 8 * (rg >> 2) + 4 * h; const float x = acc[rg] + bias; DT[(size_t)row * 32 + r] = fmaxf(x, 0.f) + log1pf(expf(-fabsf(x))); }
}
__device__ __forceinline__ void ssd_conv_pass(const Args& A_, Frame& F, int l) {
    const bf16_t* P = (const bf16_t*)(F.ws + WS_PROJ); bf16_t* XC = (bf16_t*)(F.ws + WS_HM);
    const float* cw = INP(I_CONVW) + (size_t)l * 5 * 2048; const float* cb = INP(I_CONVB) + (size_t)l * 2048;
    for (int it = F.gw; it < R * 4; it += F.NGW) {
        const int row = it >> 2, c0 = (it & 3) * 512 + F.lane * 8; const int rr = row % RB; const int lo = (rr < CTX) ? 0 : CTX, hi = (rr < CTX) ? CTX : RB;
        float acc[8];
#pragma unroll
        for (int e = 0; e < 8; ++e) acc[e] = cb[c0 + e];
#pragma unroll
        for (int k = 0; k < 5; ++k) { const int r2 = rr + k - 2;
            if (r2 >= lo && r2 < hi) { const u32x4 xv = *(const u32x4*)(P + (size_t)(row + k - 2) * LDP + PX + c0); const f32x4 w0 = *(const f32x4*)(cw + k * 2048 + c0), w1 = *(const f32x4*)(cw + k * 2048 + c0 + 4);
                acc[0] += w0[0] * bflo(xv.x); acc[1] += w0[1] * bfhi(xv.x); acc[2] += w0[2] * bflo(xv.y); acc[3] += w0[3] * bfhi(xv.y);
                acc[4] += w1[0] * bflo(xv.z); acc[5] += w1[1] * bfhi(xv.z); acc[6] += w1[2] * bflo(xv.w); acc[7] += w1[3] * bfhi(xv.w); } }
        u32x4 o; o.x = cvt_pk_bf16(siluf_(acc[0]), siluf_(acc[1])); o.y = cvt_pk_bf16(siluf_(acc[2]), siluf_(acc[3])); o.z = cvt_pk_bf16(siluf_(acc[4]), siluf_(acc[5])); o.w = cvt_pk_bf16(siluf_(acc[6]), siluf_(acc[7]));
        *(u32x4*)(XC + (size_t)row * 2048 + c0) = o;
    }
}
__device__ __forceinline__ int scan_row(int rb, int d, int step) { return d == 0 ? rb + step : (step < CTX ? rb + CTX - 1 - step : rb + (RB + CTX - 1) - step); }

__device__ __forceinline__ unsigned short bf16_1(float v) { return (unsigned short)(cvt_pk_bf16(v, 0.f) & 0xffffu); }
__device__ __forceinline__ void ssd_chain_fast(const Args& A_, Frame& F, int l, int cid) {
    constexpr int LS = 136;
    const int b = cid >> 6, d = (cid >> 5) & 1, hd = (cid >> 1) & 15, ph = cid & 1, g = hd >> 2; const int rb = b * RB;
    const bf16_t* XC = (const bf16_t*)(F.ws + WS_HM); const float* DT = (const float*)(F.ws + WS_DT); bf16_t* YD = (bf16_t*)(F.ws + WS_YD) + (size_t)d * R * 1024;
    const float a = -expf(INP(I_ALOG)[l * 32 + d * 16 + hd]);
    LAS bf16_t* Cs = (LAS bf16_t*)(F.lds); LAS bf16_t* Bs = Cs + 128 * LS; LAS bf16_t* Ms = Bs + 128 * LS; LAS bf16_t* XdT = Ms + 128 * LS; LAS bf16_t* Hb = XdT + 32 * LS;
    LAS float* csL = (LAS float*)(Hb + 32 * LS); LAS float* ecsL = csL + 128; LAS float* ewL = ecsL + 128; LAS float* misc = ewL + 128;
    const int tid = F.tid, lane = F.lane, w = F.wave, r = lane & 31, h = lane >> 5;
    f32x16 hacc;
#pragma unroll
    for (int i = 0; i < 16; ++i) hacc[i] = 0.f;
    for (int i = tid; i < 32 * LS / 2; i += 512) ((LAS unsigned*)Hb)[i] = 0u;
    u32x4 pc[4], pb[4], px; float pdt, pv0 = 0.f, pv1 = 0.f;
    const int rho0 = d ? 127 - lane : lane, rho1 = d ? 63 - lane : 64 + lane;
#define SSD_R0(k_) ((d == 0) ? rb + 128 * (k_) : ((k_) < 2 ? rb + 128 * (1 - (k_)) : rb + 256 + 128 * (33 - (k_))))
#define SSD_ISSUE(k_) do { const int r0n = SSD_R0(k_); \
        _Pragma("unroll") for (int i = 0; i < 4; ++i) { const int item = tid + 512 * i, row = item >> 4, seg = item & 15; const bf16_t* src = XC + (size_t)(r0n + row) * 2048 + g * 128 + seg * 8; pc[i] = *(const u32x4*)(src + 1536); pb[i] = *(const u32x4*)(src + 1024); } \
        { const int row = tid >> 2, seg = tid & 3; pdt = DT[(size_t)(r0n + row) * 32 + d * 16 + hd]; px = *(const u32x4*)(XC + (size_t)(r0n + row) * 2048 + hd * 64 + ph * 32 + seg * 8); } \
        if (w == 0) { pv0 = DT[(size_t)(r0n + rho0) * 32 + d * 16 + hd]; pv1 = DT[(size_t)(r0n + rho1) * 32 + d * 16 + hd]; } } while (0)
    SSD_ISSUE(0);
    for (int k = 0; k < 34; ++k) {
        const int r0 = SSD_R0(k);
        __syncthreads();
#pragma unroll
        for (int i = 0; i < 4; ++i) { const int item = tid + 512 * i, row = item >> 4, seg = item & 15; *(LAS u32x4*)(Cs + row * LS + seg * 8) = pc[i]; *(LAS u32x4*)(Bs + row * LS + seg * 8) = pb[i]; }
        { const int row = tid >> 2, seg = tid & 3; const float dtv = pdt; const u32x4 xv = px;
            LAS bf16_t* xo = XdT + (seg * 8) * LS + row;
            xo[0 * LS] = bf16_1(bflo(xv.x) * dtv); xo[1 * LS] = bf16_1(bfhi(xv.x) * dtv); xo[2 * LS] = bf16_1(bflo(xv.y) * dtv); xo[3 * LS] = bf16_1(bfhi(xv.y) * dtv);
            xo[4 * LS] = bf16_1(bflo(xv.z) * dtv); xo[5 * LS] = bf16_1(bfhi(xv.z) * dtv); xo[6 * LS] = bf16_1(bflo(xv.w) * dtv); xo[7 * LS] = bf16_1(bfhi(xv.w) * dtv); }
        if (w == 0) {
            float v0 = pv0 * a, v1 = pv1 * a;
#pragma unroll
            for (int o = 1; o < 64; o <<= 1) { const float t0 = __int_as_float(__builtin_amdgcn_ds_bpermute((lane - o) << 2, __float_as_int(v0))), t1 = __int_as_float(__builtin_amdgcn_ds_bpermute((lane - o) << 2, __float_as_int(v1))); if (lane >= o) { v0 += t0; v1 += t1; } }
            const float tot0 = __int_as_float(__builtin_amdgcn_ds_bpermute(63 << 2, __float_as_int(v0))); v1 += tot0;
            const float cend = __int_as_float(__builtin_amdgcn_ds_bpermute(63 << 2, __float_as_int(v1)));
            csL[rho0] = v0; csL[rho1] = v1; ecsL[rho0] = __builtin_amdgcn_exp2f(v0 * 1.4426950408889634f); ecsL[rho1] = __builtin_amdgcn_exp2f(v1 * 1.4426950408889634f);
            ewL[rho0] = __builtin_amdgcn_exp2f((cend - v0) * 1.4426950408889634f); ewL[rho1] = __builtin_amdgcn_exp2f((cend - v1) * 1.4426950408889634f);
            if (lane == 0) misc[0] = __builtin_amdgcn_exp2f(cend * 1.4426950408889634f);
        }
        if (k + 1 < 34) SSD_ISSUE(k + 1);
        __syncthreads();
        { const int lt = w >> 1;
#pragma unroll
          for (int q = 0; q < 2; ++q) { const int st = (w & 1) * 2 + q; const bool zero = (d == 0) ? (st > lt) : (st < lt);
            f32x16 acc;
#pragma unroll
            for (int i = 0; i < 16; ++i) acc[i] = 0.f;
            if (!zero) {
#pragma unroll
                for (int ks = 0; ks < 8; ++ks) { const bf16x8 af = *(const LAS bf16x8*)(Cs + (32 * lt + r) * LS + 16 * ks + 8 * h), bfv = *(const LAS bf16x8*)(Bs + (32 * st + r) * LS + 16 * ks + 8 * h);
                    acc = __builtin_amdgcn_mfma_f32_32x32x16_bf16(af, bfv, acc, 0, 0, 0); } }
            const int scol = 32 * st + r; const float css = csL[scol];
#pragma unroll
            for (int rg = 0; rg < 16; ++rg) { const int lrow = 32 * lt + (rg & 3) + 8 * (rg >> 2) + 4 * h; const bool valid = (d == 0) ? (scol <= lrow) : (scol >= lrow);
                const float v = valid ? acc[rg] * __builtin_amdgcn_exp2f((csL[lrow] - css) * 1.4426950408889634f) : 0.f; Ms[lrow * LS + scol] = bf16_1(v); } } }
        __syncthreads();
        if (w < 4) { const int lt = w;
            f32x16 acc;
#pragma unroll
            for (int i = 0; i < 16; ++i) acc[i] = 0.f;
#pragma unroll
            for (int ks = 0; ks < 8; ++ks) { const bf16x8 af = *(const LAS bf16x8*)(Cs + (32 * lt + r) * LS + 16 * ks + 8 * h), bfv = *(const LAS bf16x8*)(Hb + r * LS + 16 * ks + 8 * h);
                acc = __builtin_amdgcn_mfma_f32_32x32x16_bf16(af, bfv, acc, 0, 0, 0); }
#pragma unroll
            for (int rg = 0; rg < 16; ++rg) acc[rg] *= ecsL[32 * lt + (rg & 3) + 8 * (rg >> 2) + 4 * h];
#pragma unroll
            for (int ks = 0; ks < 8; ++ks) { const bool skip = (d == 0) ? (16 * ks >= 32 * (lt + 1)) : (16 * ks + 15 < 32 * lt);
                if (!skip) { const bf16x8 af = *(const LAS bf16x8*)(Ms + (32 * lt + r) * LS + 16 * ks + 8 * h), bfv = *(const LAS bf16x8*)(XdT + r * LS + 16 * ks + 8 * h);
                    acc = __builtin_amdgcn_mfma_f32_32x32x16_bf16(af, bfv, acc, 0, 0, 0); } }
            bf16_t* yo = YD + (size_t)(r0 + 32 * lt + 4 * h) * 1024 + hd * 64 + ph * 32 + r;
#pragma unroll
            for (int rg = 0; rg < 16; ++rg) yo[(size_t)((rg & 3) + 8 * (rg >> 2)) * 1024] = bf16_1(acc[rg]);
        } else { const int nt = w - 4; const float eend = misc[0];
#pragma unroll
            for (int i = 0; i < 16; ++i) hacc[i] *= eend;
#pragma unroll
            for (int ks = 0; ks < 8; ++ks) { const int k0 = 16 * ks + 8 * h; const u32x4 xa = *(const LAS u32x4*)(XdT + r * LS + k0); const f32x4 e0 = *(const LAS f32x4*)(ewL + k0), e1 = *(const LAS f32x4*)(ewL + k0 + 4);
                u32x4 aw; aw.x = cvt_pk_bf16(bflo(xa.x) * e0[0], bfhi(xa.x) * e0[1]); aw.y = cvt_pk_bf16(bflo(xa.y) * e0[2], bfhi(xa.y) * e0[3]); aw.z = cvt_pk_bf16(bflo(xa.z) * e1[0], bfhi(xa.z) * e1[1]); aw.w = cvt_pk_bf16(bflo(xa.w) * e1[2], bfhi(xa.w) * e1[3]);
                const LAS bf16_t* bp = Bs + k0 * LS + 32 * nt + r; u32x4 bw;
                bw.x = (unsigned)bp[0 * LS] | ((unsigned)bp[1 * LS] << 16); bw.y = (unsigned)bp[2 * LS] | ((unsigned)bp[3 * LS] << 16); bw.z = (unsigned)bp[4 * LS] | ((unsigned)bp[5 * LS] << 16); bw.w = (unsigned)bp[6 * LS] | ((unsigned)bp[7 * LS] << 16);
                hacc = __builtin_amdgcn_mfma_f32_32x32x16_bf16(__builtin_bit_cast(bf16x8, aw), __builtin_bit_cast(bf16x8, bw), hacc, 0, 0, 0); }
        }
        __syncthreads();
        if (w >= 4) { const int nt = w - 4;
#pragma unroll
            for (int rg = 0; rg < 16; ++rg) Hb[((rg & 3) + 8 * (rg >> 2) + 4 * h) * LS + 32 * nt + r] = bf16_1(hacc[rg]); }
    }
    __syncthreads();
#undef SSD_R0
#undef SSD_ISSUE
}
__device__ __forceinline__ void s5_setup(const Args& A_, Frame& F, int l) {
    LAS float* Pre = (LAS float*)(F.lds); LAS float* Pim = Pre + 2 * 17 * 64; LAS float* BBr = Pim + 2 * 17 * 64; LAS float* BBi = BBr + 2 * 64 * 16; LAS float* Kt = BBi + 2 * 64 * 16;
    bf16_t* Bt1 = (bf16_t*)(F.ws + WS_S5M); bf16_t* Bt2 = Bt1 + (size_t)64 * 512 * 256; float* A16 = (float*)(F.ws + WS_S5A);
    const int tid = F.tid;
    for (int g = blockIdx.x; g < 64; g += F.G) {
        if (tid < 128) { const int d = tid >> 6, n = tid & 63; const int pg_ = (l * 2 + d) * 64 + g;
            const float lre = INP(I_LRE)[pg_ * 64 + n], lim = INP(I_LIM)[pg_ * 64 + n], step = expf(INP(I_LSTEP)[pg_]);
            for (int dl = 0; dl <= 16; ++dl) { const float mag = expf(lre * step * (float)dl), ang = lim * step * (float)dl; Pre[(d * 17 + dl) * 64 + n] = mag * cosf(ang); Pim[(d * 17 + dl) * 64 + n] = mag * sinf(ang); }
            const float abr = Pre[(d * 17 + 1) * 64 + n], abi = Pim[(d * 17 + 1) * 64 + n];
            const float den = lre * lre + lim * lim; const float kre = ((abr - 1.f) * lre + abi * lim) / den, kim = (abi * lre - (abr - 1.f) * lim) / den;
            const float* br = INP(I_BRE) + ((size_t)pg_ * 64 + n) * 16; const float* bi = INP(I_BIM) + ((size_t)pg_ * 64 + n) * 16;
            for (int i = 0; i < 16; ++i) { const float x = br[i], y = bi[i]; BBr[(d * 64 + n) * 16 + i] = kre * x - kim * y; BBi[(d * 64 + n) * 16 + i] = kre * y + kim * x; }
            A16[((d * 64 + g) * 64 + n) * 2] = Pre[(d * 17 + 16) * 64 + n]; A16[((d * 64 + g) * 64 + n) * 2 + 1] = Pim[(d * 17 + 16) * 64 + n]; }
        __syncthreads();
        for (int q = 0; q < 16; ++q) { const int idx = tid + 512 * q; const int d = idx >> 12, dl = (idx >> 8) & 15, o = (idx >> 4) & 15, i = idx & 15; const int pg_ = (l * 2 + d) * 64 + g;
            const float* cr = INP(I_CRE) + ((size_t)pg_ * 16 + o) * 64; const float* ci = INP(I_CIM) + ((size_t)pg_ * 16 + o) * 64; float acc = 0.f;
            for (int n = 0; n < 64; ++n) { const float pr = Pre[(d * 17 + dl) * 64 + n], pi = Pim[(d * 17 + dl) * 64 + n], br = BBr[(d * 64 + n) * 16 + i], bi = BBi[(d * 64 + n) * 16 + i];
                acc += cr[n] * (pr * br - pi * bi) - ci[n] * (pr * bi + pi * br); }
            Kt[idx] = acc; }
        __syncthreads();
        for (int q = 0; q < 16; ++q) { const int item = tid + 512 * q; const int c1 = item >> 5, kb = (item & 31) * 8; const int rin = kb >> 4, i0 = kb & 15, rout = c1 >> 4, o = c1 & 15;
            float v[8];
#pragma unroll
            for (int e = 0; e < 8; ++e) { const int i = i0 + e; float x = 0.f; if (rout >= rin) x += Kt[((0 * 16 + (rout - rin)) * 16 + o) * 16 + i]; if (rin >= rout) x += Kt[((1 * 16 + (rin - rout)) * 16 + o) * 16 + i];
                if (rin == rout && i == o) x += INP(I_S5D)[l * 1024 + 16 * g + i]; v[e] = x; }
            u32x4 w; w.x = cvt_pk_bf16(v[0], v[1]); w.y = cvt_pk_bf16(v[2], v[3]); w.z = cvt_pk_bf16(v[4], v[5]); w.w = cvt_pk_bf16(v[6], v[7]);
            *(u32x4*)(Bt1 + ((size_t)g * 512 + c1) * 256 + kb) = w; }
        for (int q = 0; q < 16; ++q) { const int item = tid + 512 * q; const int c1 = item >> 5, kb = (item & 31) * 8; const int rin = kb >> 4, i0 = kb & 15; const int d = c1 >> 7, part = (c1 >> 6) & 1, n = c1 & 63;
            const int ex = (d == 0) ? 15 - rin : rin; const float pr = Pre[(d * 17 + ex) * 64 + n], pi = Pim[(d * 17 + ex) * 64 + n];
            float v[8];
#pragma unroll
            for (int e = 0; e < 8; ++e) { const float br = BBr[(d * 64 + n) * 16 + i0 + e], bi = BBi[(d * 64 + n) * 16 + i0 + e]; v[e] = part ? (pr * bi + pi * br) : (pr * br - pi * bi); }
            u32x4 w; w.x = cvt_pk_bf16(v[0], v[1]); w.y = cvt_pk_bf16(v[2], v[3]); w.z = cvt_pk_bf16(v[4], v[5]); w.w = cvt_pk_bf16(v[6], v[7]);
            *(u32x4*)(Bt1 + ((size_t)g * 512 + 256 + c1) * 256 + kb) = w; }
        for (int q = 0; q < 16; ++q) { const int item = tid + 512 * q; const int c2 = item >> 5, kb = (item & 31) * 8; const int rout = c2 >> 4, o = c2 & 15; const int d = kb >> 7, part = (kb >> 6) & 1, n0 = kb & 63; const int pg_ = (l * 2 + d) * 64 + g;
            const int ex = (d == 0) ? rout + 1 : 16 - rout; const float* cr = INP(I_CRE) + ((size_t)pg_ * 16 + o) * 64 + n0; const float* ci = INP(I_CIM) + ((size_t)pg_ * 16 + o) * 64 + n0;
            float v[8];
#pragma unroll
            for (int e = 0; e < 8; ++e) { const float pr = Pre[(d * 17 + ex) * 64 + n0 + e], pi = Pim[(d * 17 + ex) * 64 + n0 + e]; v[e] = part ? -(cr[e] * pi + ci[e] * pr) : (cr[e] * pr - ci[e] * pi); }
            u32x4 w; w.x = cvt_pk_bf16(v[0], v[1]); w.y = cvt_pk_bf16(v[2], v[3]); w.z = cvt_pk_bf16(v[4], v[5]); w.w = cvt_pk_bf16(v[6], v[7]);
            *(u32x4*)(Bt2 + ((size_t)g * 256 + c2) * 256 + kb) = w; }
        __syncthreads();
    }
}
__device__ __forceinline__ void s5_carry(Frame& F, int cid) {
    const int b = cid >> 7, d = (cid >> 6) & 1, g = cid & 63, n = F.lane;
    const float* ST = (const float*)(F.ws + WS_S5ST) + ((size_t)g * S5M + b * 272) * 256 + d * 128 + n; bf16_t* HP = (bf16_t*)(F.ws + WS_S5H) + ((size_t)g * 1280 + b * 272) * 256 + d * 128 + n;
    const float* A16 = (const float*)(F.ws + WS_S5A); const float ar = A16[((d * 64 + g) * 64 + n) * 2], ai = A16[((d * 64 + g) * 64 + n) * 2 + 1];
    float hr = 0.f, hi_ = 0.f;
    for (int k0 = 0; k0 < 272; k0 += 34) {
        float sr[34], si[34]; int cc[34];
#pragma unroll
        for (int e = 0; e < 34; ++e) { const int k = k0 + e; cc[e] = (d == 0) ? k : (k < 16 ? 15 - k : 287 - k); sr[e] = ST[(size_t)cc[e] * 256]; si[e] = ST[(size_t)cc[e] * 256 + 64]; }
#pragma unroll
        for (int e = 0; e < 34; ++e) { HP[(size_t)cc[e] * 256] = (bf16_t)(cvt_pk_bf16(hr, 0.f) & 0xffffu); HP[(size_t)cc[e] * 256 + 64] = (bf16_t)(cvt_pk_bf16(hi_, 0.f) & 0xffffu);
            const float nr = ar * hr - ai * hi_ + sr[e], ni = ar * hi_ + ai * hr + si[e]; hr = nr; hi_ = ni; }
    }
}
__device__ __forceinline__ void mixer_finalize(const Args& A_, Frame& F, int l) {
    bf16_t* P = (bf16_t*)(F.ws + WS_PROJ); const bf16_t* O0 = (const bf16_t*)(F.ws + WS_O); const bf16_t* O1 = O0 + (size_t)R * 1024;
    const bf16_t* XC = (const bf16_t*)(F.ws + WS_HM); const bf16_t* YD0 = (const bf16_t*)(F.ws + WS_YD); const bf16_t* YD1 = YD0 + (size_t)R * 1024;
        const float lam_init = 0.8f - 0.6f * expf(-0.3f * (float)l);
    const float* lv = INP(I_ALAM) + l * 256;
    const float s01 = wave_sum(lv[F.lane] * lv[64 + F.lane], F.lane), s23 = wave_sum(lv[128 + F.lane] * lv[192 + F.lane], F.lane);
    const float lam = expf(s01) - expf(s23) + lam_init;
    const int c0 = F.lane * 16;
    for (int row = F.gw; row < R; row += F.NGW) {
        { const u32x4 a0 = *(const u32x4*)(O0 + (size_t)row * 1024 + c0), a1 = *(const u32x4*)(O0 + (size_t)row * 1024 + c0 + 8);
          const u32x4 b0 = *(const u32x4*)(O1 + (size_t)row * 1024 + c0), b1 = *(const u32x4*)(O1 + (size_t)row * 1024 + c0 + 8);
          float v[16];
#define DIF(i, wa, wb) v[2 * (i)] = bflo(wa) - lam * bflo(wb); v[2 * (i) + 1] = bfhi(wa) - lam * bfhi(wb);
          DIF(0, a0.x, b0.x) DIF(1, a0.y, b0.y) DIF(2, a0.z, b0.z) DIF(3, a0.w, b0.w) DIF(4, a1.x, b1.x) DIF(5, a1.y, b1.y) DIF(6, a1.z, b1.z) DIF(7, a1.w, b1.w)
#undef DIF
          float ss = 0.f;
#pragma unroll
          for (int e = 0; e < 16; ++e) ss += v[e] * v[e];
          ss += shx(ss, 1, F.lane); ss += shx(ss, 2, F.lane); ss += shx(ss, 4, F.lane);
          const float rs = (1.0f / sqrtf(ss * (1.f / 128.f) + RMS_EPS)) * (1.0f - lam_init);
          const float* sw = INP(I_ASUB) + l * 128 + (c0 & 127);
          u32x4 o0, o1;
          o0.x = cvt_pk_bf16(v[0] * rs * sw[0], v[1] * rs * sw[1]); o0.y = cvt_pk_bf16(v[2] * rs * sw[2], v[3] * rs * sw[3]); o0.z = cvt_pk_bf16(v[4] * rs * sw[4], v[5] * rs * sw[5]); o0.w = cvt_pk_bf16(v[6] * rs * sw[6], v[7] * rs * sw[7]);
          o1.x = cvt_pk_bf16(v[8] * rs * sw[8], v[9] * rs * sw[9]); o1.y = cvt_pk_bf16(v[10] * rs * sw[10], v[11] * rs * sw[11]); o1.z = cvt_pk_bf16(v[12] * rs * sw[12], v[13] * rs * sw[13]); o1.w = cvt_pk_bf16(v[14] * rs * sw[14], v[15] * rs * sw[15]);
          *(u32x4*)(P + (size_t)row * LDP + PQ + c0) = o0; *(u32x4*)(P + (size_t)row * LDP + PQ + c0 + 8) = o1; }
        { const float dsk = INP(I_SSDD)[l * 16 + (c0 >> 6)];
          float v[16];
#pragma unroll
          for (int hh = 0; hh < 2; ++hh) { const u32x4 x = *(const u32x4*)(XC + (size_t)row * 2048 + c0 + 8 * hh), y0 = *(const u32x4*)(YD0 + (size_t)row * 1024 + c0 + 8 * hh), y1 = *(const u32x4*)(YD1 + (size_t)row * 1024 + c0 + 8 * hh), z = *(const u32x4*)(P + (size_t)row * LDP + PZ + c0 + 8 * hh);
#define SG(i, wx, wy0, wy1, wz) v[8 * hh + 2 * (i)] = (bflo(wx) * dsk + bflo(wy0) + bflo(wy1)) * bflo(wz); v[8 * hh + 2 * (i) + 1] = (bfhi(wx) * dsk + bfhi(wy0) + bfhi(wy1)) * bfhi(wz);
              SG(0, x.x, y0.x, y1.x, z.x) SG(1, x.y, y0.y, y1.y, z.y) SG(2, x.z, y0.z, y1.z, z.z) SG(3, x.w, y0.w, y1.w, z.w)
#undef SG
          }
          float ss = 0.f;
#pragma unroll
          for (int e = 0; e < 16; ++e) ss += v[e] * v[e];
          ss += shx(ss, 1, F.lane); ss += shx(ss, 2, F.lane); ss += shx(ss, 4, F.lane); ss += shx(ss, 8, F.lane);
          const float rs = 1.0f / sqrtf(ss * (1.f / 256.f) + RMS_EPS);
          const float* nw = INP(I_SSDN) + l * 1024 + c0;
          u32x4 o0, o1;
          o0.x = cvt_pk_bf16(v[0] * rs * nw[0], v[1] * rs * nw[1]); o0.y = cvt_pk_bf16(v[2] * rs * nw[2], v[3] * rs * nw[3]); o0.z = cvt_pk_bf16(v[4] * rs * nw[4], v[5] * rs * nw[5]); o0.w = cvt_pk_bf16(v[6] * rs * nw[6], v[7] * rs * nw[7]);
          o1.x = cvt_pk_bf16(v[8] * rs * nw[8], v[9] * rs * nw[9]); o1.y = cvt_pk_bf16(v[10] * rs * nw[10], v[11] * rs * nw[11]); o1.z = cvt_pk_bf16(v[12] * rs * nw[12], v[13] * rs * nw[13]); o1.w = cvt_pk_bf16(v[14] * rs * nw[14], v[15] * rs * nw[15]);
          *(u32x4*)(P + (size_t)row * LDP + PV + c0) = o0; *(u32x4*)(P + (size_t)row * LDP + PV + c0 + 8) = o1; }
    }
}


__global__ void __launch_bounds__(NWAVES * 64, 2) trunk_fwd(Args args) {
    extern __shared__ __attribute__((aligned(16))) unsigned char lds_raw[];
    Frame F;
    F.lds = (LAS unsigned char*)lds_raw;
    F.tid = threadIdx.x; F.lane = F.tid & 63; F.wave = __builtin_amdgcn_readfirstlane(F.tid >> 6);
    F.G = gridDim.x; { const int bx = blockIdx.x; F.vcu = (F.G % 8 == 0) ? (bx % 8) * (F.G / 8) + bx / 8 : bx; }
    F.gw = F.vcu * NWAVES + F.wave; F.NGW = F.G * NWAVES;
    F.ws = args.ws;
    volatile LAS unsigned* MISC = (volatile LAS unsigned*)(F.lds + MISC_OFF);
    for (int u = F.tid; u < (LDS_BYTES - LDSCTL_OFF) / 4; u += NWAVES * 64) ((LAS unsigned*)(F.lds + LDSCTL_OFF))[u] = 0u;
    __syncthreads();
    if (threadIdx.x < 32) ((LAS unsigned long long*)(F.lds + INTAB_OFF))[threadIdx.x] = (unsigned long long)args.in[threadIdx.x];
    __syncthreads();
    (void)xcd_barrier_post((unsigned*)(args.ws + WS_CTL) + CW_BAR, MISC + 8);
    const int lo = args.ph_lo, hi = args.ph_hi;
    const int wave0 = __builtin_amdgcn_readfirstlane((int)threadIdx.x >> 6);
    int pid = 0;
#define PH_BEGIN if (pid >= lo && pid < hi) { GAS unsigned char* wsg_ = (GAS unsigned char*)args.ws; int tid_; asm volatile("v_mbcnt_lo_u32_b32 %1, -1, 0\n\tv_mbcnt_hi_u32_b32 %1, -1, %1 ; PHASE_MARK_BEGIN %2" : "+s"(wsg_), "=v"(tid_) : "i"(__LINE__) : "memory"); tid_ += wave0 * 64; unsigned char* ws = (unsigned char*)wsg_; F.ws = ws; F.tid = tid_; F.lane = tid_ & 63; F.wave = __builtin_amdgcn_readfirstlane(tid_ >> 6); F.gw = F.vcu * NWAVES + F.wave;
#define PH_END   asm volatile("; PHASE_MARK_END %0" :: "i"(__LINE__)); if (pid + 1 < hi) { XcdBarrier bar_; bar_.bar = (unsigned*)(args.ws + WS_CTL) + CW_BAR; bar_.x = xb_xcc_id(); bar_.st = (volatile LAS unsigned*)(F.lds + MISC_OFF) + 8; xcd_barrier(bar_, wave0 * 64 + lane_now()); } } ++pid;

#define MOD ((float*)(ws + WS_MOD))
#define Hbuf ((float*)(ws + WS_H))
#define HM ((bf16_t*)(ws + WS_HM))
#define PROJ ((bf16_t*)(ws + WS_PROJ))
#define ROPEC ((float*)(ws + WS_ROPE))
#define ROPES (ROPEC + 1024)
#define WGT (ws + WS_W)

    PH_BEGIN
        s5_setup(args, F, 0);
        mod_partials(args, F);
        if (F.gw == 1) { float* idn = (float*)(ws + WS_IDENT); for (int i = F.lane; i < 2048; i += 64) { idn[i] = 1.0f; idn[2048 + i] = 0.0f; } }
        if (F.gw == 0) {
#pragma unroll
            for (int i = 0; i < 16; ++i) { const int idx = i * 64 + F.lane, pos = idx >> 4, f = idx & 15; const float inv = powf(10000.0f, -(float)f / 16.0f); const float ang = (float)pos * inv; ROPEC[idx] = cosf(ang); ROPES[idx] = sinf(ang); } }
    PH_END
    PH_BEGIN
        convert_layer_weights(args, F, 0);
        ln_pass(F, false, nullptr, nullptr, MOD, nullptr, INP(I_X), INP(I_CTX));
    PH_END

    for (int s = 0; s < 6; ++s) {
        const int l = s / 3, j = s - 3 * l;
        if (j != 1) {
            const int f = j >> 1;
            PH_BEGIN
                const int lat = (l == 1 && j == 2); pg8::Gemm g{D, D, D}; pg8::StaticOrder S; S.init(lat ? 64 : NPAN, N13 / 256, F.G, (int)blockIdx.x, HM, D, (const bf16_t*)(WGT + W_13) + (size_t)f * N13 * D, D, D, lat);
                EpiSwiGLU E{PROJ};
                pg8::gemm_phase<EpiSwiGLU, pg8::StaticOrder>(F.lds + RING_OFF, g, S, E, F.tid);
            PH_END
        } else {
            PH_BEGIN
                pg8::Gemm g{D, D, D}; pg8::StaticOrder S; S.init(NPAN, LDP / 256, F.G, (int)blockIdx.x, HM, D, (const bf16_t*)(WGT + W_IN), D, D);
                EpiProj E{PROJ, (float*)(ws + WS_DT), ROPEC, ROPES};
                pg8::gemm_phase<EpiProj, pg8::StaticOrder>(F.lds + RING_OFF, g, S, E, F.tid);
                { const int nfull = (NPAN * (LDP / 256)) % F.G;
                  if ((int)blockIdx.x >= nfull) { const int nw = (F.G - nfull) * NWAVES; for (int t = ((int)blockIdx.x - nfull) * NWAVES + F.wave; t < R / 32; t += nw) dt_tile(F, l, t); } }
            PH_END
            PH_BEGIN
                ssd_conv_pass(args, F, l);
                { pg8::Gemm g{0, 256, 256}; S5AOrder S{F.G, (int)blockIdx.x, (const char*)(PROJ + PU), (const char*)(ws + WS_S5M)};
                  EpiS5A E{(bf16_t*)(ws + WS_YS), (float*)(ws + WS_S5ST)};
                  pg8::gemm_phase<EpiS5A, S5AOrder, 1>(F.lds + RING_OFF, g, S, E, F.tid); }
            PH_END
            PH_BEGIN
                if (F.wave < 2) s5_carry(F, (int)blockIdx.x * 2 + F.wave);
                ssd_chain_fast(args, F, l, (int)blockIdx.x);
                {
                    bf16_t* Obuf = (bf16_t*)(ws + WS_O);
                    for (int i = 0;; ++i) { const int idx = i * F.G + F.vcu; if (idx >= 1024 + (l == 0 ? 64 : 0)) break;
                        int b, hh, q0, seq;
                        if (idx < 1024) { b = idx >> 8; hh = (idx >> 4) & 15; q0 = b * RB + CTX + (idx & 15) * 256; seq = RB; }
                        else { const int k = idx - 1024; b = k >> 4; hh = k & 15; q0 = b * RB; seq = CTX; }
                        const bf16_t* Q0 = PROJ + (size_t)q0 * LDP + PQ + hh * 64; const bf16_t* Kh = PROJ + (size_t)(b * RB) * LDP + PK + hh * 64; const bf16_t* Vh = PROJ + (size_t)(b * RB) * LDP + PV + (hh >> 1) * 128;
                        bf16_t* O0 = Obuf + (size_t)(hh & 1) * R * 1024 + (size_t)q0 * 1024 + (hh >> 1) * 128;
                        attn128::unit((const attn128::bf16*)Q0, (const attn128::bf16*)Kh, (const attn128::bf16*)Vh, O0, seq, (char*)lds_raw + RING_OFF, F.tid);
                    }
                }
            PH_END
            PH_BEGIN
                mixer_finalize(args, F, l);
                { pg8::Gemm g{256, 256, 256}; S5COrder S{F.G, (int)blockIdx.x, (const char*)(ws + WS_S5H), (const char*)((bf16_t*)(ws + WS_S5M) + (size_t)64 * 512 * 256)};
                  EpiS5C E{(const bf16_t*)(ws + WS_YS), PROJ};
                  pg8::gemm_phase<EpiS5C, S5COrder>(F.lds + RING_OFF, g, S, E, F.tid); }
            PH_END
            PH_BEGIN
                pg8::Gemm g{LDP, 1024, 1024}; pg8::StaticOrder S; S.init(l == 1 ? 64 : NPAN, 4, F.G, (int)blockIdx.x, PROJ + PU, LDP, (const bf16_t*)(WGT + W_GLU), 1024, 1024, l == 1);
                EpiGlu E{PROJ, INP(I_GLUB) + l * 1024};
                pg8::gemm_phase<EpiGlu, pg8::StaticOrder>(F.lds + RING_OFF, g, S, E, F.tid);
            PH_END
            PH_BEGIN
                pg8::Gemm g{LDP, 3072, 3072}; pg8::StaticOrder S; S.init(l == 1 ? 64 : NPAN, 8, F.G, (int)blockIdx.x, PROJ, LDP, (const bf16_t*)(WGT + W_B), 3072, 3072, l == 1);
                EpiMerge E{PROJ, HM};
                pg8::gemm_phase<EpiMerge, pg8::StaticOrder, 0, true>(F.lds + RING_OFF, g, S, E, F.tid);
            PH_END
        }
        PH_BEGIN
            const int RK = (j == 1) ? D : DFF; const bf16_t* RA = (j == 1) ? HM : PROJ; const bf16_t* RBt = (j == 1) ? (const bf16_t*)(WGT + W_O) : (const bf16_t*)(WGT + W_2) + (size_t)(j >> 1) * D * DFF;
            const int lat = (l == 1 && j >= 1); pg8::Gemm g{RK, RK, RK}; pg8::StaticOrder S; S.init(64, D / 256, F.G, (int)blockIdx.x, RA, RK, RBt, RK, RK, 1, lat ? 0 : 128);
            const float* lg_ = (s == 0) ? (const float*)(ws + WS_IDENT) : INP(I_LNG) + (size_t)(s - 1) * D; const float* lb_ = (s == 0) ? (const float*)(ws + WS_IDENT) + 2048 : INP(I_LNB) + (size_t)(s - 1) * D;
            EpiResid E{(_Float16*)(ws + WS_H), (float*)(ws + WS_HC), MOD + (size_t)l * 5 * NMOD + (3 * j + 2) * D, lg_, lb_, (const float*)(ws + WS_STATS)};
            pg8::gemm_phase<EpiResid, pg8::StaticOrder>(F.lds + RING_OFF, g, S, E, F.tid);
        PH_END
        PH_BEGIN
            const bool fin = (s == 5);
            const int ln_ = (j == 2) ? l + 1 : l, jn = (j == 2) ? 0 : j + 1;
            ln_pass(F, true, INP(I_LNG) + (size_t)(l * 3 + j) * D, INP(I_LNB) + (size_t)(l * 3 + j) * D, fin ? nullptr : MOD + (size_t)ln_ * 5 * NMOD + 3 * jn * D, fin ? args.out : nullptr);
            if (s == 2) { s5_setup(args, F, 1); __syncthreads(); convert_layer_weights(args, F, 1); }
        PH_END
    }
#undef PH_BEGIN
#undef PH_END
}

static int count_phases() { int n = 2; for (int s = 0; s < 6; ++s) n += ((s % 3) != 1 ? 1 : 6) + 2; return n; }
extern "C" void kernel_launch(void* const* d_in, const int* in_sizes, int n_in, void* d_out, int out_size, void* d_ws, size_t ws_size, hipStream_t stream) {
    static int grid = 0;
    if (grid == 0) {
        if (n_in != 32 || out_size != NB * SEQ * D || ws_size < WS_END) { fprintf(stderr, "kernel_launch: unexpected shapes (n_in %d, out %d, ws %zu < %zu)\n", n_in, out_size, ws_size, (size_t)WS_END); grid = -1; return; }
        int dev = 0, cus = 0, per_cu = 0;
        if (hipGetDevice(&dev) != hipSuccess || hipDeviceGetAttribute(&cus, hipDeviceAttributeMultiprocessorCount, dev) != hipSuccess) { grid = -1; return; }
        if (hipFuncSetAttribute((const void*)trunk_fwd, hipFuncAttributeMaxDynamicSharedMemorySize, LDS_BYTES) != hipSuccess) { fprintf(stderr, "kernel_launch: hipFuncSetAttribute failed\n"); grid = -1; return; }
        if (hipOccupancyMaxActiveBlocksPerMultiprocessor(&per_cu, (const void*)trunk_fwd, NWAVES * 64, LDS_BYTES) != hipSuccess || per_cu < 1) fprintf(stderr, "kernel_launch: occupancy query says %d\n", per_cu);
        (void)hipGetLastError();
        grid = cus;
    }
    if (grid < 0) return;
    (void)in_sizes;
    if (hipMemsetAsync((char*)d_ws + WS_CTL, 0, 2 * MiB  , stream) != hipSuccess) return;
    Args a{};
    for (int i = 0; i < 32; ++i) a.in[i] = (const float*)d_in[i];
    a.out = (float*)d_out; a.ws = (unsigned char*)d_ws;
    const int nph = count_phases();
#if MK_PER_PHASE
    for (int p = 0; p < nph; ++p) { a.ph_lo = p; a.ph_hi = p + 1; hipLaunchKernelGGL(trunk_fwd, dim3(grid), dim3(NWAVES * 64), LDS_BYTES, stream, a); }
#else
    a.ph_lo = 0; a.ph_hi = nph;
    hipLaunchKernelGGL(trunk_fwd, dim3(grid), dim3(NWAVES * 64), LDS_BYTES, stream, a);
#endif
    const hipError_t le = hipPeekAtLastError();
    if (le != hipSuccess) fprintf(stderr, "kernel_launch: launch failed: %s\n", hipGetErrorName(le));
}
```

Measured before the change: 10.15 ms.

## Fuse differential-attention combine into attention unit and restructure several mixer passes

Each attention unit now processes both sub-heads of a differential head in sequence. It stages the first output in LDS and applies the lambda subtraction, RMS sub-norm and scaling in place before writing straight into the projection buffer. This removes the separate O0/O1 round trip through global memory in mixer_finalize. Other changes in the same commit: the SSD conv processes 8 rows per wave with a register sliding window, the S5 input is written in a blocked layout from the projection epilogue, S5 states are stored as bf16, and the residual epilogue prefetches its loads. The launcher now refuses to run on devices without exactly 256 CUs, and bf16 state storage may cost some precision.

```diff
diff --git a/kernel.hip b/kernel.hip
--- a/kernel.hip
+++ b/kernel.hip
@@ -220,21 +220,33 @@
                             unsafeAtomicAdd(p, v[0]); unsafeAtomicAdd(p + 1, v[1]); unsafeAtomicAdd(p + 2, v[2]); unsafeAtomicAdd(p + 3, v[3]); } }
             return;
         }
-#pragma unroll
-        for (int bj = 0; bj < 2; ++bj)
+        f32x2 st[2][4];
+#pragma unroll
+        for (int ai = 0; ai < 2; ++ai)
+#pragma unroll
+            for (int m = 0; m < 4; ++m) st[ai][m] = *(const f32x2*)(stats + (size_t)(u.pm * 256 + rl0 + ai * 128 + m * 16) * 2);
+#pragma unroll
+        for (int bj = 0; bj < 2; ++bj) {
+            h16x4 tv[2][2][4];
+#pragma unroll
+            for (int n = 0; n < 2; ++n)
+#pragma unroll
+                for (int ai = 0; ai < 2; ++ai)
+#pragma unroll
+                    for (int m = 0; m < 4; ++m) tv[n][ai][m] = *(const h16x4*)(H + (size_t)(u.pm * 256 + rl0 + ai * 128 + m * 16) * D + col0 + bj * 128 + n * 16);
 #pragma unroll
             for (int n = 0; n < 2; ++n) { const int c = col0 + bj * 128 + n * 16; const f32x4 gv = *(const f32x4*)(gate + (size_t)mi * NMOD + c);
                 const f32x4 g4 = *(const f32x4*)(lng + c) * DN_ALPHA, b4 = *(const f32x4*)(lnb + c) * DN_ALPHA;
 #pragma unroll
                 for (int ai = 0; ai < 2; ++ai)
 #pragma unroll
-                    for (int m = 0; m < 4; ++m) { const size_t row = (size_t)(u.pm * 256 + rl0 + ai * 128 + m * 16); _Float16* p = H + row * D + c; const f32x4 t = ld_h4(p);
-                        const f32x2 st = *(const f32x2*)(stats + row * 2);
-                        st_h4(p, (t - st.x) * st.y * g4 + b4 + gv * acc[ai][bj][m][n]); } }
+                    for (int m = 0; m < 4; ++m) { const h16x4 h = tv[n][ai][m]; const f32x4 t = (f32x4){(float)h[0], (float)h[1], (float)h[2], (float)h[3]};
+                        st_h4(H + (size_t)(u.pm * 256 + rl0 + ai * 128 + m * 16) * D + c, (t - st[ai][m].x) * st[ai][m].y * g4 + b4 + gv * acc[ai][bj][m][n]); } }
+            asm volatile("" ::: "memory"); }
     }
 };
 struct EpiProj {
-    bf16_t* P; float* DT; const float* rc; const float* rs;
+    bf16_t* P; float* DT; const float* rc; const float* rs; bf16_t* U2;
     __device__ __forceinline__ void operator()(const f32x4 (&acc)[2][2][4][2], const pg8::Unit& u, int wr, int wc, int, int) const { const int ln_ = lane_now(); const int fr = ln_ & 15, fq = ln_ >> 4;
         const int pp = u.pm % PPB; const int row0 = u.pm * 256 + wr * 64 + fr;
         const int pn = u.pn;
@@ -272,6 +284,10 @@
 #pragma unroll
                         for (int e = 0; e < 4; ++e) { q0 |= (unsigned)fmaxf(__builtin_rintf(v0[e] * 255.0f), 1.0f) << (8 * e); q1 |= (unsigned)fmaxf(__builtin_rintf(v1[e] * 255.0f), 1.0f) << (8 * e); }
                         *(unsigned*)gb = q0; *(unsigned*)(gb + 16) = q1; continue; }
+                    if (pn >= 24 && pn < 28) {
+                        bf16_t* u2 = U2 + ((size_t)(((pn - 24) * 256 + bj * 128 + wc * 32) >> 4) * R + (size_t)(u.pm * 256 + rl)) * 16 + 4 * fq;
+                        u32x2 a0, a1; a0.x = cvt_pk_bf16(v0[0], v0[1]); a0.y = cvt_pk_bf16(v0[2], v0[3]); a1.x = cvt_pk_bf16(v1[0], v1[1]); a1.y = cvt_pk_bf16(v1[2], v1[3]);
+                        *(u32x2*)u2 = a0; *(u32x2*)(u2 + (size_t)R * 16) = a1; continue; }
                     v0 = v0 * sc; v1 = v1 * sc;
                     u32x2 w0, w1; w0.x = cvt_pk_bf16(v0[0], v0[1]); w0.y = cvt_pk_bf16(v0[2], v0[3]); w1.x = cvt_pk_bf16(v1[0], v1[1]); w1.y = cvt_pk_bf16(v1[2], v1[3]);
                     *(u32x2*)(rowp + bj * 128) = w0; *(u32x2*)(rowp + bj * 128 + 16) = w1; } }
@@ -343,11 +359,11 @@
     __device__ __forceinline__ bool next(int i, pg8::Unit& u) const {
         const int idx = i * G + c; if (idx >= 640) return false;
         const int g = idx / 10, r = idx - 10 * g, nt = r / 5, mt = r - 5 * nt;
-        u.pm = mt; u.pn = nt; u.aux = g; u.kt = 4; u.a = A + (size_t)(16 * g) * 2 + (size_t)mt * 256 * 16 * LDP * 2; u.b = B + (size_t)(g * 512 + nt * 256) * 256 * 2; return true;
+        u.pm = mt; u.pn = nt; u.aux = g; u.kt = 4; u.a = A + ((size_t)g * (R / 16) + (size_t)mt * 256) * 256 * 2; u.b = B + (size_t)(g * 512 + nt * 256) * 256 * 2; return true;
     }
 };
 struct EpiS5A {
-    bf16_t* YL; float* ST;
+    bf16_t* YL; bf16_t* ST;
     __device__ __forceinline__ void operator()(const f32x4 (&acc)[2][2][4][2], const pg8::Unit& u, int wr, int wc, int, int) const { const int ln_ = lane_now(); const int fr = ln_ & 15, fq = ln_ >> 4;
         const int g = u.aux;
 #pragma unroll
@@ -359,7 +375,7 @@
 #pragma unroll
                     for (int n = 0; n < 2; ++n) { const f32x4 v = acc[ai][bj][m][n];
                         if (u.pn == 0) { const int rho = 8 * bj + 2 * wc + n; u32x2 w; w.x = cvt_pk_bf16(v[0], v[1]); w.y = cvt_pk_bf16(v[2], v[3]); *(u32x2*)(YL + (size_t)(16 * mr + rho) * 1024 + 16 * g + 4 * fq) = w; }
-                        else *(f32x4*)(ST + ((size_t)g * S5M + mr) * 256 + bj * 128 + wc * 32 + n * 16 + 4 * fq) = v; } } }
+                        else { u32x2 w; w.x = cvt_pk_bf16(v[0], v[1]); w.y = cvt_pk_bf16(v[2], v[3]); *(u32x2*)(ST + ((size_t)g * S5M + mr) * 256 + bj * 128 + wc * 32 + n * 16 + 4 * fq) = w; } } } }
     }
 };
 struct S5COrder {
@@ -392,8 +408,8 @@
 
 namespace attn128 {
 using bf16 = __hip_bfloat16;
-constexpr int NW = 8, QBLK = 32, KVBLK = 64, LDQ = LDP, LDK = LDP, LDO = 1024;
-constexpr size_t SHM_V = KVBLK * 128 * 2, SHM_K = KVBLK * 64 * 2, SHM_ATTN = 2 * SHM_V + 2 * SHM_K + NW * 64 * 4;
+constexpr int NW = 8, QBLK = 32, KVBLK = 64, LDQ = LDP, LDK = LDP, LDOB = LDP;
+constexpr size_t SHM_V = KVBLK * 128 * 2, SHM_K = KVBLK * 64 * 2, SHM_ATTN = 2 * SHM_V + 2 * SHM_K + NW * 64 * 4, SHM_TOTAL = SHM_ATTN + NW * 8192;
 constexpr float THRL = 11.5f;
 #define A128_KSWZ(row, colB) ((row) * 128 + ((colB) ^ (((row) & 7) << 4)))
 #define A128_SBAR() __builtin_amdgcn_sched_barrier(0)
@@ -457,7 +473,12 @@
 __device__ __forceinline__ void pv_d0(f32x16* o, int vb, bf16x8 pa0, bf16x8 pa1, bf16x8 pa2, bf16x8 pa3) {
   pv_one<0>(o[0], vb, pa0, pa1, pa2, pa3); pv_one<1>(o[1], vb, pa0, pa1, pa2, pa3); pv_one<2>(o[2], vb, pa0, pa1, pa2, pa3); pv_one<3>(o[3], vb, pa0, pa1, pa2, pa3);
 }
-__device__ __forceinline__ void unit(const bf16* __restrict__ Qb, const bf16* __restrict__ Kh, const bf16* __restrict__ Vh, bf16_t* __restrict__ Ob, int seq, char* lds, const int tid) {
+__device__ __forceinline__ void unit(const bf16* __restrict__ Qb0, const bf16* __restrict__ Kh0, const bf16* __restrict__ Vh, bf16_t* Ob, int seq, char* lds, const int tid_in, const float lam, const float onem, const float* __restrict__ subw) {
+#pragma unroll 1
+ for (int mp = 0; mp < 2; ++mp) {
+  int tid = tid_in; asm volatile("" : "+v"(tid));
+  bf16_t* stage = (bf16_t*)(lds + SHM_ATTN) + (tid >> 6) * 4096;
+  const bf16* Qb = Qb0 + mp * 64; const bf16* Kh = Kh0 + mp * 64;
   const int wid = __builtin_amdgcn_readfirstlane(tid >> 6), lane = tid & 63, r32 = lane & 31, hi = lane >> 5;
   char* V_lds = lds; char* K_lds = lds + 2 * SHM_V;
   float* ws = (float*)(lds + 2 * SHM_V + 2 * SHM_K) + wid * 64; float* li_l = ws; float* al_l = ws + 32;
@@ -508,12 +529,33 @@
   float rli[16];
 #pragma unroll
   for (int r = 0; r < 16; ++r) rli[r] = __builtin_amdgcn_rcpf(li_l[crow(r, hi)]);
-  bf16_t* Ow = Ob + (long)(wid * QBLK) * LDO;
-#pragma unroll
-  for (int r = 0; r < 16; ++r) { const int orow = crow(r, hi);
-#pragma unroll
-    for (int d0 = 0; d0 < 4; ++d0) Ow[(long)orow * LDO + d0 * 32 + r32] = (bf16_t)(cvt_pk_bf16(o[d0][r] * rli[r], 0.f) & 0xffffu); }
+  if (mp == 0) {
+#pragma unroll
+    for (int r = 0; r < 16; ++r)
+#pragma unroll
+      for (int d0 = 0; d0 < 4; ++d0) stage[(r * 4 + d0) * 64 + lane] = (bf16_t)(cvt_pk_bf16(o[d0][r] * rli[r], 0.f) & 0xffffu);
+  } else {
+    float ss[16];
+#pragma unroll
+    for (int r = 0; r < 16; ++r) { float q = 0.f;
+#pragma unroll
+      for (int d0 = 0; d0 < 4; ++d0) { const float a = bf1(stage[(r * 4 + d0) * 64 + lane]) - lam * bf1((bf16_t)(cvt_pk_bf16(o[d0][r] * rli[r], 0.f) & 0xffffu)); o[d0][r] = a; q += a * a; }
+      ss[r] = q; }
+#pragma unroll
+    for (int m = 1; m < 32; m <<= 1)
+#pragma unroll
+      for (int r = 0; r < 16; ++r) ss[r] += __int_as_float(__builtin_amdgcn_ds_bpermute((lane ^ m) << 2, __float_as_int(ss[r])));
+    float sw[4];
+#pragma unroll
+    for (int d0 = 0; d0 < 4; ++d0) sw[d0] = subw[d0 * 32 + r32] * onem;
+    bf16_t* Ow = Ob + (long)(wid * QBLK) * LDOB;
+#pragma unroll
+    for (int r = 0; r < 16; ++r) { const int orow = crow(r, hi); const float rs = 1.0f / sqrtf(ss[r] * (1.f / 128.f) + RMS_EPS);
+#pragma unroll
+      for (int d0 = 0; d0 < 4; ++d0) Ow[(long)orow * LDOB + d0 * 32 + r32] = (bf16_t)(cvt_pk_bf16(o[d0][r] * rs * sw[d0], 0.f) & 0xffffu); }
+  }
   __syncthreads();
+ }
 #undef A128_SLOAD
 #undef A128_SWRITE
 #undef A128_SWAIT
@@ -588,7 +630,7 @@
 constexpr int RING_OFF = 0, RING_BYTES = 131072;
 constexpr int LDSCTL_OFF = RING_BYTES, MISC_OFF = LDSCTL_OFF + 320;
 constexpr int LDS_BYTES = 147456;
-static_assert(attn128::SHM_ATTN <= (size_t)RING_BYTES, "attention scratch fits the ring");
+static_assert(attn128::SHM_TOTAL <= (size_t)RING_BYTES, "attention scratch fits the ring");
 
 struct Args { const float* in[32]; float* out; unsigned char* ws; int ph_lo, ph_hi; };
 constexpr int INTAB_OFF = LDSCTL_OFF + 1024;
@@ -735,18 +777,23 @@
 __device__ __forceinline__ void ssd_conv_pass(const Args& A_, Frame& F, int l) {
     const bf16_t* P = (const bf16_t*)(F.ws + WS_PROJ); bf16_t* XC = (bf16_t*)(F.ws + WS_HM);
     const float* cw = INP(I_CONVW) + (size_t)l * 5 * 2048; const float* cb = INP(I_CONVB) + (size_t)l * 2048;
-    for (int it = F.gw; it < R * 4; it += F.NGW) {
-        const int row = it >> 2, c0 = (it & 3) * 512 + F.lane * 8; const int rr = row % RB; const int lo = (rr < CTX) ? 0 : CTX, hi = (rr < CTX) ? CTX : RB;
-        float acc[8];
-#pragma unroll
-        for (int e = 0; e < 8; ++e) acc[e] = cb[c0 + e];
-#pragma unroll
-        for (int k = 0; k < 5; ++k) { const int r2 = rr + k - 2;
-            if (r2 >= lo && r2 < hi) { const u32x4 xv = *(const u32x4*)(P + (size_t)(row + k - 2) * LDP + PX + c0); const f32x4 w0 = *(const f32x4*)(cw + k * 2048 + c0), w1 = *(const f32x4*)(cw + k * 2048 + c0 + 4);
-                acc[0] += w0[0] * bflo(xv.x); acc[1] += w0[1] * bfhi(xv.x); acc[2] += w0[2] * bflo(xv.y); acc[3] += w0[3] * bfhi(xv.y);
-                acc[4] += w1[0] * bflo(xv.z); acc[5] += w1[1] * bfhi(xv.z); acc[6] += w1[2] * bflo(xv.w); acc[7] += w1[3] * bfhi(xv.w); } }
-        u32x4 o; o.x = cvt_pk_bf16(siluf_(acc[0]), siluf_(acc[1])); o.y = cvt_pk_bf16(siluf_(acc[2]), siluf_(acc[3])); o.z = cvt_pk_bf16(siluf_(acc[4]), siluf_(acc[5])); o.w = cvt_pk_bf16(siluf_(acc[6]), siluf_(acc[7]));
-        *(u32x4*)(XC + (size_t)row * 2048 + c0) = o;
+    for (int it = F.gw; it < (R / 8) * 4; it += F.NGW) {
+        const int r0 = (it >> 2) * 8, c0 = (it & 3) * 512 + F.lane * 8; const int rr0 = r0 % RB; const int lo = (rr0 < CTX) ? 0 : CTX, hi = (rr0 < CTX) ? CTX : RB;
+        u32x4 x[12];
+#pragma unroll
+        for (int h = 0; h < 12; ++h) { const int r2 = rr0 + h - 2; x[h] = (r2 >= lo && r2 < hi) ? *(const u32x4*)(P + (size_t)(r0 + h - 2) * LDP + PX + c0) : (u32x4){0u, 0u, 0u, 0u}; }
+        f32x4 w0[5], w1[5];
+#pragma unroll
+        for (int k = 0; k < 5; ++k) { w0[k] = *(const f32x4*)(cw + k * 2048 + c0); w1[k] = *(const f32x4*)(cw + k * 2048 + c0 + 4); }
+        const f32x4 b0 = *(const f32x4*)(cb + c0), b1 = *(const f32x4*)(cb + c0 + 4);
+#pragma unroll
+        for (int jr = 0; jr < 8; ++jr) { f32x4 a0 = b0, a1 = b1;
+#pragma unroll
+            for (int k = 0; k < 5; ++k) { const u32x4 xv = x[jr + k];
+                a0[0] += w0[k][0] * bflo(xv.x); a0[1] += w0[k][1] * bfhi(xv.x); a0[2] += w0[k][2] * bflo(xv.y); a0[3] += w0[k][3] * bfhi(xv.y);
+                a1[0] += w1[k][0] * bflo(xv.z); a1[1] += w1[k][1] * bfhi(xv.z); a1[2] += w1[k][2] * bflo(xv.w); a1[3] += w1[k][3] * bfhi(xv.w); }
+            u32x4 o; o.x = cvt_pk_bf16(siluf_(a0[0]), siluf_(a0[1])); o.y = cvt_pk_bf16(siluf_(a0[2]), siluf_(a0[3])); o.z = cvt_pk_bf16(siluf_(a1[0]), siluf_(a1[1])); o.w = cvt_pk_bf16(siluf_(a1[2]), siluf_(a1[3]));
+            *(u32x4*)(XC + (size_t)(r0 + jr) * 2048 + c0) = o; }
     }
 }
 __device__ __forceinline__ int scan_row(int rb, int d, int step) { return d == 0 ? rb + step : (step < CTX ? rb + CTX - 1 - step : rb + (RB + CTX - 1) - step); }
@@ -889,43 +936,23 @@
 }
 __device__ __forceinline__ void s5_carry(Frame& F, int cid) {
     const int b = cid >> 7, d = (cid >> 6) & 1, g = cid & 63, n = F.lane;
-    const float* ST = (const float*)(F.ws + WS_S5ST) + ((size_t)g * S5M + b * 272) * 256 + d * 128 + n; bf16_t* HP = (bf16_t*)(F.ws + WS_S5H) + ((size_t)g * 1280 + b * 272) * 256 + d * 128 + n;
+    const bf16_t* ST = (const bf16_t*)(F.ws + WS_S5ST) + ((size_t)g * S5M + b * 272) * 256 + d * 128 + n; bf16_t* HP = (bf16_t*)(F.ws + WS_S5H) + ((size_t)g * 1280 + b * 272) * 256 + d * 128 + n;
     const float* A16 = (const float*)(F.ws + WS_S5A); const float ar = A16[((d * 64 + g) * 64 + n) * 2], ai = A16[((d * 64 + g) * 64 + n) * 2 + 1];
     float hr = 0.f, hi_ = 0.f;
     for (int k0 = 0; k0 < 272; k0 += 34) {
         float sr[34], si[34]; int cc[34];
 #pragma unroll
-        for (int e = 0; e < 34; ++e) { const int k = k0 + e; cc[e] = (d == 0) ? k : (k < 16 ? 15 - k : 287 - k); sr[e] = ST[(size_t)cc[e] * 256]; si[e] = ST[(size_t)cc[e] * 256 + 64]; }
+        for (int e = 0; e < 34; ++e) { const int k = k0 + e; cc[e] = (d == 0) ? k : (k < 16 ? 15 - k : 287 - k); sr[e] = bf1(ST[(size_t)cc[e] * 256]); si[e] = bf1(ST[(size_t)cc[e] * 256 + 64]); }
 #pragma unroll
         for (int e = 0; e < 34; ++e) { HP[(size_t)cc[e] * 256] = (bf16_t)(cvt_pk_bf16(hr, 0.f) & 0xffffu); HP[(size_t)cc[e] * 256 + 64] = (bf16_t)(cvt_pk_bf16(hi_, 0.f) & 0xffffu);
             const float nr = ar * hr - ai * hi_ + sr[e], ni = ar * hi_ + ai * hr + si[e]; hr = nr; hi_ = ni; }
     }
 }
 __device__ __forceinline__ void mixer_finalize(const Args& A_, Frame& F, int l) {
-    bf16_t* P = (bf16_t*)(F.ws + WS_PROJ); const bf16_t* O0 = (const bf16_t*)(F.ws + WS_O); const bf16_t* O1 = O0 + (size_t)R * 1024;
+    bf16_t* P = (bf16_t*)(F.ws + WS_PROJ);
     const bf16_t* XC = (const bf16_t*)(F.ws + WS_HM); const bf16_t* YD0 = (const bf16_t*)(F.ws + WS_YD); const bf16_t* YD1 = YD0 + (size_t)R * 1024;
-        const float lam_init = 0.8f - 0.6f * expf(-0.3f * (float)l);
-    const float* lv = INP(I_ALAM) + l * 256;
-    const float s01 = wave_sum(lv[F.lane] * lv[64 + F.lane], F.lane), s23 = wave_sum(lv[128 + F.lane] * lv[192 + F.lane], F.lane);
-    const float lam = expf(s01) - expf(s23) + lam_init;
-    const int c0 = F.lane * 16;
+        const int c0 = F.lane * 16;
     for (int row = F.gw; row < R; row += F.NGW) {
-        { const u32x4 a0 = *(const u32x4*)(O0 + (size_t)row * 1024 + c0), a1 = *(const u32x4*)(O0 + (size_t)row * 1024 + c0 + 8);
-          const u32x4 b0 = *(const u32x4*)(O1 + (size_t)row * 1024 + c0), b1 = *(const u32x4*)(O1 + (size_t)row * 1024 + c0 + 8);
-          float v[16];
-#define DIF(i, wa, wb) v[2 * (i)] = bflo(wa) - lam * bflo(wb); v[2 * (i) + 1] = bfhi(wa) - lam * bfhi(wb);
-          DIF(0, a0.x, b0.x) DIF(1, a0.y, b0.y) DIF(2, a0.z, b0.z) DIF(3, a0.w, b0.w) DIF(4, a1.x, b1.x) DIF(5, a1.y, b1.y) DIF(6, a1.z, b1.z) DIF(7, a1.w, b1.w)
-#undef DIF
-          float ss = 0.f;
-#pragma unroll
-          for (int e = 0; e < 16; ++e) ss += v[e] * v[e];
-          ss += shx(ss, 1, F.lane); ss += shx(ss, 2, F.lane); ss += shx(ss, 4, F.lane);
-          const float rs = (1.0f / sqrtf(ss * (1.f / 128.f) + RMS_EPS)) * (1.0f - lam_init);
-          const float* sw = INP(I_ASUB) + l * 128 + (c0 & 127);
-          u32x4 o0, o1;
-          o0.x = cvt_pk_bf16(v[0] * rs * sw[0], v[1] * rs * sw[1]); o0.y = cvt_pk_bf16(v[2] * rs * sw[2], v[3] * rs * sw[3]); o0.z = cvt_pk_bf16(v[4] * rs * sw[4], v[5] * rs * sw[5]); o0.w = cvt_pk_bf16(v[6] * rs * sw[6], v[7] * rs * sw[7]);
-          o1.x = cvt_pk_bf16(v[8] * rs * sw[8], v[9] * rs * sw[9]); o1.y = cvt_pk_bf16(v[10] * rs * sw[10], v[11] * rs * sw[11]); o1.z = cvt_pk_bf16(v[12] * rs * sw[12], v[13] * rs * sw[13]); o1.w = cvt_pk_bf16(v[14] * rs * sw[14], v[15] * rs * sw[15]);
-          *(u32x4*)(P + (size_t)row * LDP + PQ + c0) = o0; *(u32x4*)(P + (size_t)row * LDP + PQ + c0 + 8) = o1; }
         { const float dsk = INP(I_SSDD)[l * 16 + (c0 >> 6)];
           float v[16];
 #pragma unroll
@@ -1001,29 +1028,31 @@
         } else {
             PH_BEGIN
                 pg8::Gemm g{D, D, D}; pg8::StaticOrder S; S.init(NPAN, LDP / 256, F.G, (int)blockIdx.x, HM, D, (const bf16_t*)(WGT + W_IN), D, D);
-                EpiProj E{PROJ, (float*)(ws + WS_DT), ROPEC, ROPES};
+                EpiProj E{PROJ, (float*)(ws + WS_DT), ROPEC, ROPES, (bf16_t*)(ws + WS_O)};
                 pg8::gemm_phase<EpiProj, pg8::StaticOrder>(F.lds + RING_OFF, g, S, E, F.tid);
                 { const int nfull = (NPAN * (LDP / 256)) % F.G;
                   if ((int)blockIdx.x >= nfull) { const int nw = (F.G - nfull) * NWAVES; for (int t = ((int)blockIdx.x - nfull) * NWAVES + F.wave; t < R / 32; t += nw) dt_tile(F, l, t); } }
             PH_END
             PH_BEGIN
                 ssd_conv_pass(args, F, l);
-                { pg8::Gemm g{0, 256, 256}; S5AOrder S{F.G, (int)blockIdx.x, (const char*)(PROJ + PU), (const char*)(ws + WS_S5M)};
-                  EpiS5A E{(bf16_t*)(ws + WS_YS), (float*)(ws + WS_S5ST)};
-                  pg8::gemm_phase<EpiS5A, S5AOrder, 1>(F.lds + RING_OFF, g, S, E, F.tid); }
+                { pg8::Gemm g{256, 256, 256}; S5AOrder S{F.G, (int)blockIdx.x, (const char*)(ws + WS_O), (const char*)(ws + WS_S5M)};
+                  EpiS5A E{(bf16_t*)(ws + WS_YS), (bf16_t*)(ws + WS_S5ST)};
+                  pg8::gemm_phase<EpiS5A, S5AOrder>(F.lds + RING_OFF, g, S, E, F.tid); }
             PH_END
             PH_BEGIN
                 if (F.wave < 2) s5_carry(F, (int)blockIdx.x * 2 + F.wave);
                 ssd_chain_fast(args, F, l, (int)blockIdx.x);
                 {
-                    bf16_t* Obuf = (bf16_t*)(ws + WS_O);
-                    for (int i = 0;; ++i) { const int idx = i * F.G + F.vcu; if (idx >= 1024 + (l == 0 ? 64 : 0)) break;
-                        int b, hh, q0, seq;
-                        if (idx < 1024) { b = idx >> 8; hh = (idx >> 4) & 15; q0 = b * RB + CTX + (idx & 15) * 256; seq = RB; }
-                        else { const int k = idx - 1024; b = k >> 4; hh = k & 15; q0 = b * RB; seq = CTX; }
-                        const bf16_t* Q0 = PROJ + (size_t)q0 * LDP + PQ + hh * 64; const bf16_t* Kh = PROJ + (size_t)(b * RB) * LDP + PK + hh * 64; const bf16_t* Vh = PROJ + (size_t)(b * RB) * LDP + PV + (hh >> 1) * 128;
-                        bf16_t* O0 = Obuf + (size_t)(hh & 1) * R * 1024 + (size_t)q0 * 1024 + (hh >> 1) * 128;
-                        attn128::unit((const attn128::bf16*)Q0, (const attn128::bf16*)Kh, (const attn128::bf16*)Vh, O0, seq, (char*)lds_raw + RING_OFF, F.tid);
+                    const float lam_init = 0.8f - 0.6f * expf(-0.3f * (float)l);
+                    const float* lv = INP(I_ALAM) + l * 256;
+                    const float s01 = wave_sum(lv[F.lane] * lv[64 + F.lane], F.lane), s23 = wave_sum(lv[128 + F.lane] * lv[192 + F.lane], F.lane);
+                    const float lam = expf(s01) - expf(s23) + lam_init;
+                    for (int i = 0;; ++i) { const int idx = i * F.G + F.vcu; if (idx >= 512 + (l == 0 ? 32 : 0)) break;
+                        int b, h, q0, seq;
+                        if (idx < 512) { b = idx >> 7; h = (idx >> 4) & 7; q0 = b * RB + CTX + (idx & 15) * 256; seq = RB; }
+                        else { const int k = idx - 512; b = k >> 3; h = k & 7; q0 = b * RB; seq = CTX; }
+                        const bf16_t* Q0 = PROJ + (size_t)q0 * LDP + PQ + h * 128; const bf16_t* Kh = PROJ + (size_t)(b * RB) * LDP + PK + h * 128; const bf16_t* Vh = PROJ + (size_t)(b * RB) * LDP + PV + h * 128;
+                        attn128::unit((const attn128::bf16*)Q0, (const attn128::bf16*)Kh, (const attn128::bf16*)Vh, PROJ + (size_t)q0 * LDP + PQ + h * 128, seq, (char*)lds_raw + RING_OFF, F.tid, lam, 1.0f - lam_init, INP(I_ASUB) + l * 128);
                     }
                 }
             PH_END
@@ -1072,6 +1101,7 @@
         if (hipFuncSetAttribute((const void*)trunk_fwd, hipFuncAttributeMaxDynamicSharedMemorySize, LDS_BYTES) != hipSuccess) { fprintf(stderr, "kernel_launch: hipFuncSetAttribute failed\n"); grid = -1; return; }
         if (hipOccupancyMaxActiveBlocksPerMultiprocessor(&per_cu, (const void*)trunk_fwd, NWAVES * 64, LDS_BYTES) != hipSuccess || per_cu < 1) fprintf(stderr, "kernel_launch: occupancy query says %d\n", per_cu);
         (void)hipGetLastError();
+        if (cus != 256) { fprintf(stderr, "kernel_launch: this kernel deals its SSD chains / carries / attention units over exactly 256 workgroups (one per CU); device reports %d CUs; nothing launched\n", cus); grid = -1; return; }
         grid = cus;
     }
     if (grid < 0) return;
```

Measured after the change: 10.00 ms. Within noise of the previous version (-1.5%).
